# Optimization experiments

Hardware: AMD Instinct MI355X
Metric: run time of the kernel (lower is better)

## Reference

```python
"""Hybrid conditioned decoder trunk: one inference step for a prompt group and a sample group.

Layer i uses token mixer (i mod 3): 0 = chunked causal gMLP spatial gating, 1 = Conformer
convolution module, 2 = multi-head latent attention (MLA, compressed latent KV + decoupled
rotary key). Every layer (post-norm DeepNorm + adaLN conditioning):
  s1, a1, g1, s2, a2, g2 = split(silu(c) @ ada_w[i] + ada_b[i])
  x <- LN(ALPHA * x + g1 * mixer(x * (1 + a1) + s1))
  x <- LN(ALPHA * x + g2 * SwiGLU(x * (1 + a2) + s2))

Inputs:
  x_prompt    (BATCH, SEQ, D_MODEL)        positions 0..SEQ-1
  x_sample    (DEC_BATCH, DEC_SEQ, D_MODEL) positions PAST_LEN..PAST_LEN+DEC_SEQ-1
  cache_ckv   (N_MLA_LAYERS, N_POOL, PAGE_SIZE, MLA_KV_RANK)  paged normalised latent rows
  cache_krope (N_MLA_LAYERS, N_POOL, PAGE_SIZE, MLA_ROPE)     paged rotated decoupled keys
  state_conv  (N_CONV_LAYERS, DEC_BATCH, CONV_WIDTH-1, D_MODEL) last GLU output rows
  page_table  (DEC_BATCH, N_PAGES) int32, N_PAGES = PAST_LEN // PAGE_SIZE
  c_prompt (BATCH, D_MODEL), c_sample (DEC_BATCH, D_MODEL), then weights.
Returns the tuple:
  y_prompt          (BATCH, SEQ, D_MODEL)
  y_sample          (DEC_BATCH, DEC_SEQ, D_MODEL)
  new_ckv_prompt    (N_MLA_LAYERS, BATCH, SEQ, MLA_KV_RANK)
  new_krope_prompt  (N_MLA_LAYERS, BATCH, SEQ, MLA_ROPE)
  new_ckv_sample    (N_MLA_LAYERS, DEC_BATCH, DEC_SEQ, MLA_KV_RANK)
  new_krope_sample  (N_MLA_LAYERS, DEC_BATCH, DEC_SEQ, MLA_ROPE)
  new_conv_prompt   (N_CONV_LAYERS, BATCH, CONV_WIDTH-1, D_MODEL)
  new_conv_sample   (N_CONV_LAYERS, DEC_BATCH, CONV_WIDTH-1, D_MODEL)
  new_gmlp_v_sample (N_GMLP_LAYERS, DEC_BATCH, DEC_SEQ, GMLP_DIM)  first rows of the new chunk
"""
import jax, jax.numpy as jnp
from jax import lax

D_MODEL = 1024
BATCH = 4
SEQ = 4096
DEPTH = 4
DEC_BATCH = 128
DEC_SEQ = 8
PAST_LEN = 8192
PAGE_SIZE = 128

N_MIXERS = 3
N_GMLP_LAYERS = (DEPTH + 2) // 3
N_CONV_LAYERS = (DEPTH + 1) // 3
N_MLA_LAYERS = DEPTH // 3

ALPHA = (2.0 * DEPTH) ** 0.25
BETA = (8.0 * DEPTH) ** -0.25
LN_EPS = 1e-5
RMS_EPS = 1e-6

GMLP_DIM = 2 * D_MODEL
GMLP_GROUPS = 8
GMLP_CHUNK = 128

CONV_WIDTH = 31

MLA_HEADS = 8
MLA_Q_RANK = 384
MLA_KV_RANK = 256
MLA_NOPE = 128
MLA_ROPE = 64
MLA_V = 128
ROPE_THETA = 10000.0
Q_BLOCK = 128
MLA_SCALE = (MLA_NOPE + MLA_ROPE) ** -0.5

FFN_DIM = ((8 * D_MODEL + 3 * 256 - 1) // (3 * 256)) * 256


def layer_norm(x, g, b):
    xf = x.astype(jnp.float32)
    mu = jnp.mean(xf, -1, keepdims=True)
    var = jnp.mean(jnp.square(xf - mu), -1, keepdims=True)
    return ((xf - mu) * lax.rsqrt(var + LN_EPS)).astype(x.dtype) * g + b


def rms_norm(x, g):
    xf = x.astype(jnp.float32)
    return (xf * lax.rsqrt(jnp.mean(jnp.square(xf), -1, keepdims=True) + RMS_EPS)).astype(x.dtype) * g


def rope(x, pos):
    half = x.shape[-1] // 2
    inv = ROPE_THETA ** (-jnp.arange(half, dtype=jnp.float32) / half)
    ang = pos.astype(jnp.float32)[:, None] * inv[None, :]
    cos = jnp.cos(ang)[None, :, None, :].astype(x.dtype)
    sin = jnp.sin(ang)[None, :, None, :].astype(x.dtype)
    x1, x2 = x[..., :half], x[..., half:]
    return jnp.concatenate([x1 * cos - x2 * sin, x2 * cos + x1 * sin], -1)


def adaln(c, w, b):
    m = (jax.nn.silu(c) @ w + b).reshape(c.shape[0], 6, 1, D_MODEL)
    return m[:, 0], m[:, 1], m[:, 2], m[:, 3], m[:, 4], m[:, 5]


def swiglu_ffn(h, wg, wu, wd):
    return (jax.nn.silu(h @ wg) * (h @ wu)) @ wd


def gmlp_mixer(h, w_in, ln_g, ln_b, w_s, b_s, w_out):
    bsz, t, _ = h.shape
    z = jax.nn.gelu(h @ w_in, approximate=False)
    u, v = z[..., :GMLP_DIM], z[..., GMLP_DIM:]
    v = layer_norm(v, ln_g, ln_b)
    l = min(t, GMLP_CHUNK)
    n = t // l
    cg = GMLP_DIM // GMLP_GROUPS
    causal = jnp.tril(jnp.ones((l, l), dtype=bool))
    w = jnp.where(causal[None], w_s[:, :l, :l], 0)
    vc = v.reshape(bsz, n, l, GMLP_GROUPS, cg)
    mixed = jnp.einsum('gts,bnsgc->bntgc', w, vc) + b_s[:, :l].T[None, None, :, :, None]
    y = (u * mixed.reshape(bsz, t, GMLP_DIM)) @ w_out
    return y, v


def conv_module(h, ctx, w_pw1, b_pw1, w_dw, b_dw, ln_g, ln_b, w_pw2, b_pw2):
    a = h @ w_pw1 + b_pw1
    a = a[..., :D_MODEL] * jax.nn.sigmoid(a[..., D_MODEL:])
    full = jnp.concatenate([ctx, a], 1)
    y = lax.conv_general_dilated(full, w_dw[:, None, :], window_strides=(1,), padding='VALID',
                                 dimension_numbers=('NWC', 'WIO', 'NWC'),
                                 feature_group_count=D_MODEL) + b_dw
    y = jax.nn.silu(layer_norm(y, ln_g, ln_b))
    return y @ w_pw2 + b_pw2, full[:, -(CONV_WIDTH - 1):]


def mla_project(h, pos, w_down, g_q, g_kv, w_uq, w_uk):
    bsz, t, _ = h.shape
    d = h @ w_down
    q_lat = rms_norm(d[..., :MLA_Q_RANK], g_q)
    ckv = rms_norm(d[..., MLA_Q_RANK:MLA_Q_RANK + MLA_KV_RANK], g_kv)
    kr = rope(d[..., MLA_Q_RANK + MLA_KV_RANK:][:, :, None, :], pos)[:, :, 0]
    q = (q_lat @ w_uq).reshape(bsz, t, MLA_HEADS, MLA_NOPE + MLA_ROPE)
    q_abs = jnp.einsum('bthn,chn->bthc', q[..., :MLA_NOPE], w_uk)
    q_rope = rope(q[..., MLA_NOPE:], pos)
    return q_abs, q_rope, ckv, kr


def mla_out(ctx, w_uv, w_o):
    bsz, t = ctx.shape[:2]
    o = jnp.einsum('bthc,chv->bthv', ctx, w_uv).reshape(bsz, t, MLA_HEADS * MLA_V)
    return o @ w_o


def mla_prompt_attend(q_abs, q_rope, ckv, kr):
    bsz, t = q_abs.shape[:2]
    nb = t // Q_BLOCK
    qa = q_abs.reshape(bsz, nb, Q_BLOCK, MLA_HEADS, MLA_KV_RANK).swapaxes(0, 1)
    qr = q_rope.reshape(bsz, nb, Q_BLOCK, MLA_HEADS, MLA_ROPE).swapaxes(0, 1)
    key_pos = jnp.arange(t)

    def block(args):
        qa_b, qr_b, start = args
        s = (jnp.einsum('bqhc,bkc->bhqk', qa_b, ckv)
             + jnp.einsum('bqhr,bkr->bhqk', qr_b, kr)).astype(jnp.float32) * MLA_SCALE
        q_pos = start + jnp.arange(Q_BLOCK)
        s = jnp.where(key_pos[None, :] <= q_pos[:, None], s, -jnp.inf)
        p = jax.nn.softmax(s, -1).astype(ckv.dtype)
        return jnp.einsum('bhqk,bkc->bqhc', p, ckv)

    ctx = lax.map(block, (qa, qr, jnp.arange(nb) * Q_BLOCK))
    return ctx.swapaxes(0, 1).reshape(bsz, t, MLA_HEADS, MLA_KV_RANK)


def mla_sample_attend(q_abs, q_rope, ckv_new, kr_new, ckv_past, kr_past):
    t = q_abs.shape[1]
    p_len = ckv_past.shape[1]
    s_past = (jnp.einsum('bqhc,bkc->bhqk', q_abs, ckv_past)
              + jnp.einsum('bqhr,bkr->bhqk', q_rope, kr_past)).astype(jnp.float32) * MLA_SCALE
    s_new = (jnp.einsum('bqhc,bkc->bhqk', q_abs, ckv_new)
             + jnp.einsum('bqhr,bkr->bhqk', q_rope, kr_new)).astype(jnp.float32) * MLA_SCALE
    s_new = jnp.where(jnp.tril(jnp.ones((t, t), dtype=bool)), s_new, -jnp.inf)
    p = jax.nn.softmax(jnp.concatenate([s_past, s_new], -1), -1).astype(ckv_new.dtype)
    return (jnp.einsum('bhqk,bkc->bqhc', p[..., :p_len], ckv_past)
            + jnp.einsum('bhqk,bkc->bqhc', p[..., p_len:], ckv_new))


def setup_inputs(seed: int = 0) -> dict:
    key = jax.random.key(seed)
    ks = iter(jax.random.split(key, 48))
    f32 = jnp.float32

    def nrm(shape, scale):
        return jax.random.normal(next(ks), shape, f32) * scale

    def gain(shape):
        return 1.0 + nrm(shape, 0.01)

    n_pages = PAST_LEN // PAGE_SIZE
    n_pool = (DEC_BATCH * n_pages * 5) // 4
    d = D_MODEL
    inputs = {}
    inputs['x_prompt'] = nrm((BATCH, SEQ, d), 1.0)
    inputs['x_sample'] = nrm((DEC_BATCH, DEC_SEQ, d), 1.0)
    inputs['cache_ckv'] = nrm((N_MLA_LAYERS, n_pool, PAGE_SIZE, MLA_KV_RANK), 1.0)
    inputs['cache_krope'] = nrm((N_MLA_LAYERS, n_pool, PAGE_SIZE, MLA_ROPE), 1.0)
    inputs['state_conv'] = nrm((N_CONV_LAYERS, DEC_BATCH, CONV_WIDTH - 1, d), 0.5)
    perm = jax.random.permutation(next(ks), n_pool)[:DEC_BATCH * n_pages]
    inputs['page_table'] = perm.reshape(DEC_BATCH, n_pages).astype(jnp.int32)
    inputs['c_prompt'] = nrm((BATCH, d), 1.0)
    inputs['c_sample'] = nrm((DEC_BATCH, d), 1.0)
    inputs['ada_w'] = nrm((DEPTH, d, 6 * d), d ** -0.5)
    inputs['ada_b'] = nrm((DEPTH, 6 * d), 0.01)
    inputs['ln_mix_g'] = gain((DEPTH, d))
    inputs['ln_mix_b'] = nrm((DEPTH, d), 0.01)
    inputs['ln_ffn_g'] = gain((DEPTH, d))
    inputs['ln_ffn_b'] = nrm((DEPTH, d), 0.01)
    inputs['ffn_w_gate'] = nrm((DEPTH, d, FFN_DIM), d ** -0.5)
    inputs['ffn_w_up'] = nrm((DEPTH, d, FFN_DIM), d ** -0.5 * BETA)
    inputs['ffn_w_down'] = nrm((DEPTH, FFN_DIM, d), FFN_DIM ** -0.5 * BETA)
    inputs['gmlp_w_in'] = nrm((N_GMLP_LAYERS, d, 2 * GMLP_DIM), d ** -0.5)
    inputs['gmlp_ln_g'] = gain((N_GMLP_LAYERS, GMLP_DIM))
    inputs['gmlp_ln_b'] = nrm((N_GMLP_LAYERS, GMLP_DIM), 0.01)
    inputs['gmlp_w_s'] = nrm((N_GMLP_LAYERS, GMLP_GROUPS, GMLP_CHUNK, GMLP_CHUNK), GMLP_CHUNK ** -0.5)
    inputs['gmlp_b_s'] = 1.0 + nrm((N_GMLP_LAYERS, GMLP_GROUPS, GMLP_CHUNK), 0.1)
    inputs['gmlp_w_out'] = nrm((N_GMLP_LAYERS, GMLP_DIM, d), GMLP_DIM ** -0.5 * BETA)
    inputs['conv_w_pw1'] = nrm((N_CONV_LAYERS, d, 2 * d), d ** -0.5)
    inputs['conv_b_pw1'] = nrm((N_CONV_LAYERS, 2 * d), 0.01)
    inputs['conv_w_dw'] = nrm((N_CONV_LAYERS, CONV_WIDTH, d), CONV_WIDTH ** -0.5)
    inputs['conv_b_dw'] = nrm((N_CONV_LAYERS, d), 0.01)
    inputs['conv_ln_g'] = gain((N_CONV_LAYERS, d))
    inputs['conv_ln_b'] = nrm((N_CONV_LAYERS, d), 0.01)
    inputs['conv_w_pw2'] = nrm((N_CONV_LAYERS, d, d), d ** -0.5 * BETA)
    inputs['conv_b_pw2'] = nrm((N_CONV_LAYERS, d), 0.01)
    inputs['mla_w_down'] = nrm((N_MLA_LAYERS, d, MLA_Q_RANK + MLA_KV_RANK + MLA_ROPE), d ** -0.5)
    inputs['mla_g_q'] = gain((N_MLA_LAYERS, MLA_Q_RANK))
    inputs['mla_g_kv'] = gain((N_MLA_LAYERS, MLA_KV_RANK))
    inputs['mla_w_uq'] = nrm((N_MLA_LAYERS, MLA_Q_RANK, MLA_HEADS * (MLA_NOPE + MLA_ROPE)), MLA_Q_RANK ** -0.5)
    inputs['mla_w_uk'] = nrm((N_MLA_LAYERS, MLA_KV_RANK, MLA_HEADS, MLA_NOPE), MLA_KV_RANK ** -0.5)
    inputs['mla_w_uv'] = nrm((N_MLA_LAYERS, MLA_KV_RANK, MLA_HEADS, MLA_V), MLA_KV_RANK ** -0.5 * BETA)
    inputs['mla_w_o'] = nrm((N_MLA_LAYERS, MLA_HEADS * MLA_V, d), (MLA_HEADS * MLA_V) ** -0.5 * BETA)
    return inputs


def reference(x_prompt, x_sample, cache_ckv, cache_krope, state_conv, page_table, c_prompt, c_sample,
              ada_w, ada_b, ln_mix_g, ln_mix_b, ln_ffn_g, ln_ffn_b, ffn_w_gate, ffn_w_up, ffn_w_down,
              gmlp_w_in, gmlp_ln_g, gmlp_ln_b, gmlp_w_s, gmlp_b_s, gmlp_w_out,
              conv_w_pw1, conv_b_pw1, conv_w_dw, conv_b_dw, conv_ln_g, conv_ln_b, conv_w_pw2, conv_b_pw2,
              mla_w_down, mla_g_q, mla_g_kv, mla_w_uq, mla_w_uk, mla_w_uv, mla_w_o):
    dec_b = x_sample.shape[0]
    past_len = page_table.shape[1] * cache_ckv.shape[2]
    pos_p = jnp.arange(x_prompt.shape[1])
    pos_s = past_len + jnp.arange(x_sample.shape[1])
    xp, xs = x_prompt, x_sample
    ckv_p_rows, kr_p_rows, ckv_s_rows, kr_s_rows = [], [], [], []
    conv_p_states, conv_s_states, gmlp_v_rows = [], [], []
    for i in range(DEPTH):
        kind, j = i % N_MIXERS, i // N_MIXERS
        sh1p, sc1p, g1p, sh2p, sc2p, g2p = adaln(c_prompt, ada_w[i], ada_b[i])
        sh1s, sc1s, g1s, sh2s, sc2s, g2s = adaln(c_sample, ada_w[i], ada_b[i])
        hp = xp * (1 + sc1p) + sh1p
        hs = xs * (1 + sc1s) + sh1s
        if kind == 0:
            op, _ = gmlp_mixer(hp, gmlp_w_in[j], gmlp_ln_g[j], gmlp_ln_b[j], gmlp_w_s[j], gmlp_b_s[j], gmlp_w_out[j])
            os_, v_s = gmlp_mixer(hs, gmlp_w_in[j], gmlp_ln_g[j], gmlp_ln_b[j], gmlp_w_s[j], gmlp_b_s[j], gmlp_w_out[j])
            gmlp_v_rows.append(v_s)
        elif kind == 1:
            ctx0 = jnp.zeros((xp.shape[0], CONV_WIDTH - 1, D_MODEL), xp.dtype)
            op, st_p = conv_module(hp, ctx0, conv_w_pw1[j], conv_b_pw1[j], conv_w_dw[j], conv_b_dw[j],
                                   conv_ln_g[j], conv_ln_b[j], conv_w_pw2[j], conv_b_pw2[j])
            os_, st_s = conv_module(hs, state_conv[j], conv_w_pw1[j], conv_b_pw1[j], conv_w_dw[j], conv_b_dw[j],
                                    conv_ln_g[j], conv_ln_b[j], conv_w_pw2[j], conv_b_pw2[j])
            conv_p_states.append(st_p)
            conv_s_states.append(st_s)
        else:
            qa, qr, ckv, kr = mla_project(hp, pos_p, mla_w_down[j], mla_g_q[j], mla_g_kv[j], mla_w_uq[j], mla_w_uk[j])
            op = mla_out(mla_prompt_attend(qa, qr, ckv, kr), mla_w_uv[j], mla_w_o[j])
            ckv_p_rows.append(ckv)
            kr_p_rows.append(kr)
            qa, qr, ckv, kr = mla_project(hs, pos_s, mla_w_down[j], mla_g_q[j], mla_g_kv[j], mla_w_uq[j], mla_w_uk[j])
            ckv_past = cache_ckv[j, page_table].reshape(dec_b, past_len, MLA_KV_RANK)
            kr_past = cache_krope[j, page_table].reshape(dec_b, past_len, MLA_ROPE)
            os_ = mla_out(mla_sample_attend(qa, qr, ckv, kr, ckv_past, kr_past), mla_w_uv[j], mla_w_o[j])
            ckv_s_rows.append(ckv)
            kr_s_rows.append(kr)
        xp = layer_norm(ALPHA * xp + g1p * op, ln_mix_g[i], ln_mix_b[i])
        xs = layer_norm(ALPHA * xs + g1s * os_, ln_mix_g[i], ln_mix_b[i])
        fp = swiglu_ffn(xp * (1 + sc2p) + sh2p, ffn_w_gate[i], ffn_w_up[i], ffn_w_down[i])
        fs = swiglu_ffn(xs * (1 + sc2s) + sh2s, ffn_w_gate[i], ffn_w_up[i], ffn_w_down[i])
        xp = layer_norm(ALPHA * xp + g2p * fp, ln_ffn_g[i], ln_ffn_b[i])
        xs = layer_norm(ALPHA * xs + g2s * fs, ln_ffn_g[i], ln_ffn_b[i])
    return (xp, xs, jnp.stack(ckv_p_rows), jnp.stack(kr_p_rows), jnp.stack(ckv_s_rows), jnp.stack(kr_s_rows),
            jnp.stack(conv_p_states), jnp.stack(conv_s_states), jnp.stack(gmlp_v_rows))
```

## Files before the change

### kernel.hip

```cpp
#include <hip/hip_runtime.h>
#include <cstdio>
#include <cstdint>
#include <cmath>
namespace pg8 {
#define PG8_LAS __attribute__((address_space(3)))
typedef unsigned short bf16_t;
typedef short bf16x8 __attribute__((ext_vector_type(8)));
typedef float f32x4 __attribute__((ext_vector_type(4)));
typedef unsigned u32x4 __attribute__((ext_vector_type(4)));
constexpr int BM = 256, BK = 64, HALF = 128, HTB = HALF * BK * 2  , STAGE_BYTES = 8 * HTB, NXCD = 8, WGM = 8;

__host__ __device__ __forceinline__ int lds_byte(int r, int c) { const int st = (r >> 4) * 2 + (c >> 5), rr = r & 15, cc = c & 31, ob = rr * 64 + cc * 2; return st * 1024 + (ob ^ (((ob >> 9) & 1) << 5)); }
__host__ __device__ __forceinline__ void stage_rc(int b, int& R, int& C) { const int st = b / 1024, sb = b % 1024, swz = sb ^ (((sb >> 9) & 1) << 5); R = (st >> 1) * 16 + swz / 64; C = (st & 1) * 32 + (swz % 64) / 2; }
__host__ __device__ __forceinline__ int perm32(int rho) { const int n = rho >> 4, i = rho & 15; return 8 * (i >> 2) + 4 * n + (i & 3); }

struct Unit { int pm, pn; };
struct Gemm { const bf16_t* A; const bf16_t* Bt; int M, N, K; };

struct StaticOrder {
    int nM, nN, nwg, G, c;
    __host__ __device__ void init(int M, int N, int G_, int c_) { nM = M / BM; nN = N / BM; nwg = nM * nN; G = G_; c = c_; }
    __host__ __device__ bool next(int i, Unit& u) const {
        const long L = (long)i * G + c; if (L >= nwg) return false;
        int wgid = (int)L; { const int q = nwg / NXCD, r = nwg % NXCD, xcd = wgid % NXCD, off = wgid / NXCD; wgid = (xcd < r ? xcd * (q + 1) : r * (q + 1) + (xcd - r) * q) + off; }
        const int nig = WGM * nN, gid = wgid / nig, fm = gid * WGM, gsz = (nM - fm) < WGM ? (nM - fm) : WGM;
        u.pm = fm + ((wgid % nig) % gsz); u.pn = (wgid % nig) / gsz; return true;
    }
    __device__ __forceinline__ void a_ready(const Unit&) const {}
    __device__ __forceinline__ void done(const Unit&) const {}
};

__device__ __forceinline__ unsigned cvt_pk_bf16(float lo, float hi) { unsigned r; asm volatile("v_cvt_pk_bf16_f32 %0, %1, %2" : "=v"(r) : "v"(lo), "v"(hi)); return r; }
typedef float f32x2 __attribute__((ext_vector_type(2)));
__device__ __forceinline__ f32x2 gelu_pk(f32x2 v) {
    const f32x2 av = __builtin_elementwise_abs(v), d = av * 0.2316418882f + 1.0f;
    f32x2 t; t.x = __builtin_amdgcn_rcpf(d.x); t.y = __builtin_amdgcn_rcpf(d.y);
    f32x2 q = t * 0.5307027145f + (-0.7265760135f); q = q * t + 0.7107068705f; q = q * t + (-0.142248368f); q = q * t + 0.127414796f; q = q * t;
    const f32x2 s = (v * v) * (-0.72134752044f);
    f32x2 e; e.x = __builtin_amdgcn_exp2f(s.x); e.y = __builtin_amdgcn_exp2f(s.y);
    const f32x2 m = v * (q * e), r = v - m;
    f32x2 o; o.x = v.x < 0.f ? m.x : r.x; o.y = v.y < 0.f ? m.y : r.y; return o;
}

constexpr int NP_ROWS = 16384, NS_ROWS = 1024, M_ROWS = NP_ROWS + NS_ROWS, NCOND = 132, DM = 1024;
constexpr float DN_ALPHA = 1.681792830507429f;
__device__ __forceinline__ int cond_of(int row) { return row < NP_ROWS ? (row >> 12) : 4 + ((row - NP_ROWS) >> 3); }
__device__ __forceinline__ int posidx_of(int row) { return row < NP_ROWS ? (row & 4095) : 4096 + ((row - NP_ROWS) & 7); }
__device__ __forceinline__ float silu_f(float g) { return g * __builtin_amdgcn_rcpf(1.0f + __builtin_amdgcn_exp2f(-1.4426950408889634f * g)); }
__device__ __forceinline__ float sigm_f(float g) { return __builtin_amdgcn_rcpf(1.0f + __builtin_amdgcn_exp2f(-1.4426950408889634f * g)); }


struct EpiGmlpIn {
    static constexpr bool PERM = true, AFTER_DRAIN = false;
    bf16_t* U; bf16_t* V; f32x2* stats;
    __device__ __forceinline__ void operator()(const f32x4 (&acc)[2][2][4][2], const Unit& u, int wr, int wc, int fr, int fq) const {
        const int row0 = u.pm * BM + wr * 64 + fr; const bool isv = u.pn >= 8;
        bf16_t* base = isv ? V : U; const int col0 = (isv ? (u.pn - 8) : u.pn) * BM + wc * 32 + 8 * fq;
#pragma unroll
        for (int ai = 0; ai < 2; ++ai)
#pragma unroll
            for (int m = 0; m < 4; ++m) { const int row = row0 + ai * HALF + m * 16; bf16_t* rowp = base + (size_t)row * 2048 + col0; float s = 0.f, ss = 0.f;
#pragma unroll
                for (int bj = 0; bj < 2; ++bj) { const f32x4 v0 = acc[ai][bj][m][0], v1 = acc[ai][bj][m][1];
                    const f32x2 a = gelu_pk((f32x2){v0[0], v0[1]}), b = gelu_pk((f32x2){v0[2], v0[3]}), c = gelu_pk((f32x2){v1[0], v1[1]}), d = gelu_pk((f32x2){v1[2], v1[3]});
                    s += ((a.x + a.y) + (b.x + b.y)) + ((c.x + c.y) + (d.x + d.y));
                    ss += ((a.x * a.x + a.y * a.y) + (b.x * b.x + b.y * b.y)) + ((c.x * c.x + c.y * c.y) + (d.x * d.x + d.y * d.y));
                    u32x4 w; w.x = cvt_pk_bf16(a.x, a.y); w.y = cvt_pk_bf16(b.x, b.y); w.z = cvt_pk_bf16(c.x, c.y); w.w = cvt_pk_bf16(d.x, d.y);
                    *(u32x4*)(rowp + bj * HALF) = w; }
                if (isv) { s += __shfl_xor(s, 16); s += __shfl_xor(s, 32); ss += __shfl_xor(ss, 16); ss += __shfl_xor(ss, 32);
                    if (fq == 0) stats[(size_t)row * 32 + (u.pn - 8) * 4 + wc] = (f32x2){s, ss}; } }
    }
};
struct EpiResid {
    static constexpr bool PERM = false, AFTER_DRAIN = false;
    const float* x; float* pre; const float* gate;
    const float* bias;
    __device__ __forceinline__ void operator()(const f32x4 (&acc)[2][2][4][2], const Unit& u, int wr, int wc, int fr, int fq) const {
        const int row0 = u.pm * BM + wr * 64 + fr, col0 = u.pn * BM + wc * 32 + 4 * fq;
        f32x4 bv[2][2];
#pragma unroll
        for (int bj = 0; bj < 2; ++bj)
#pragma unroll
            for (int n = 0; n < 2; ++n) bv[bj][n] = bias ? *(const f32x4*)(bias + col0 + bj * HALF + n * 16) : (f32x4){0.f, 0.f, 0.f, 0.f};
#pragma unroll
        for (int ai = 0; ai < 2; ++ai)
#pragma unroll
            for (int m = 0; m < 4; ++m) { const int row = row0 + ai * HALF + m * 16; const float* gp = gate + (size_t)cond_of(row) * 6144 + col0;
                const float* xp = x + (size_t)row * DM + col0; float* pp = pre + (size_t)row * DM + col0;
#pragma unroll
                for (int bj = 0; bj < 2; ++bj)
#pragma unroll
                    for (int n = 0; n < 2; ++n) { const int o = bj * HALF + n * 16; const f32x4 xv = *(const f32x4*)(xp + o), gv = *(const f32x4*)(gp + o);
                        *(f32x4*)(pp + o) = xv * DN_ALPHA + gv * (acc[ai][bj][m][n] + bv[bj][n]); } }
    }
};
struct EpiSwiglu {
    static constexpr bool PERM = true, AFTER_DRAIN = false;
    bf16_t* act;
    __device__ __forceinline__ void operator()(const f32x4 (&acc)[2][2][4][2], const Unit& u, int wr, int wc, int fr, int fq) const {
        const int row0 = u.pm * BM + wr * 64 + fr, col0 = u.pn * HALF + wc * 32 + 8 * fq;
#pragma unroll
        for (int ai = 0; ai < 2; ++ai)
#pragma unroll
            for (int m = 0; m < 4; ++m) { const int row = row0 + ai * HALF + m * 16; float o[8];
#pragma unroll
                for (int n = 0; n < 2; ++n)
#pragma unroll
                    for (int e = 0; e < 4; ++e) o[n * 4 + e] = silu_f(acc[ai][0][m][n][e]) * acc[ai][1][m][n][e];
                u32x4 w; w.x = cvt_pk_bf16(o[0], o[1]); w.y = cvt_pk_bf16(o[2], o[3]); w.z = cvt_pk_bf16(o[4], o[5]); w.w = cvt_pk_bf16(o[6], o[7]);
                *(u32x4*)(act + (size_t)row * 2816 + col0) = w; }
    }
};
struct EpiGlu {
    static constexpr bool PERM = true, AFTER_DRAIN = false;
    bf16_t* glu; const float* bias; float* st_p; float* st_s;
    __device__ __forceinline__ void operator()(const f32x4 (&acc)[2][2][4][2], const Unit& u, int wr, int wc, int fr, int fq) const {
        const int row0 = u.pm * BM + wr * 64 + fr, col0 = u.pn * HALF + wc * 32 + 8 * fq;
        f32x4 b0[2], b1[2];
#pragma unroll
        for (int n = 0; n < 2; ++n) { b0[n] = *(const f32x4*)(bias + col0 + 4 * n); b1[n] = *(const f32x4*)(bias + 1024 + col0 + 4 * n); }
#pragma unroll
        for (int ai = 0; ai < 2; ++ai)
#pragma unroll
            for (int m = 0; m < 4; ++m) { const int row = row0 + ai * HALF + m * 16; float o[8];
#pragma unroll
                for (int n = 0; n < 2; ++n)
#pragma unroll
                    for (int e = 0; e < 4; ++e) o[n * 4 + e] = (acc[ai][0][m][n][e] + b0[n][e]) * sigm_f(acc[ai][1][m][n][e] + b1[n][e]);
                u32x4 w; w.x = cvt_pk_bf16(o[0], o[1]); w.y = cvt_pk_bf16(o[2], o[3]); w.z = cvt_pk_bf16(o[4], o[5]); w.w = cvt_pk_bf16(o[6], o[7]);
                *(u32x4*)(glu + (size_t)row * DM + col0) = w;
                float* sp = nullptr;
                if (row < NP_ROWS) { const int t = row & 4095; if (t >= 4066) sp = st_p + ((size_t)(row >> 12) * 30 + (t - 4066)) * DM + col0; }
                else { const int s = row - NP_ROWS; sp = st_s + ((size_t)(s >> 3) * 30 + 22 + (s & 7)) * DM + col0; }
                if (sp) { *(f32x4*)sp = (f32x4){o[0], o[1], o[2], o[3]}; *(f32x4*)(sp + 4) = (f32x4){o[4], o[5], o[6], o[7]}; } }
    }
};
struct EpiF32 {
    static constexpr bool PERM = false, AFTER_DRAIN = false;
    float* C; int ldc;
    __device__ __forceinline__ void operator()(const f32x4 (&acc)[2][2][4][2], const Unit& u, int wr, int wc, int fr, int fq) const {
        const int row0 = u.pm * BM + wr * 64 + fr, col0 = u.pn * BM + wc * 32 + 4 * fq;
#pragma unroll
        for (int ai = 0; ai < 2; ++ai)
#pragma unroll
            for (int m = 0; m < 4; ++m) { float* rowp = C + (size_t)(row0 + ai * HALF + m * 16) * ldc + col0;
#pragma unroll
                for (int bj = 0; bj < 2; ++bj)
#pragma unroll
                    for (int n = 0; n < 2; ++n) *(f32x4*)(rowp + bj * HALF + n * 16) = acc[ai][bj][m][n]; }
    }
};
struct EpiQ {
    static constexpr bool PERM = true, AFTER_DRAIN = false;
    bf16_t* q; float qscale;
    __device__ __forceinline__ void operator()(const f32x4 (&acc)[2][2][4][2], const Unit& u, int wr, int wc, int fr, int fq) const {
        const int row0 = u.pm * BM + wr * 64 + fr, col0 = u.pn * BM + wc * 32 + 8 * fq;
#pragma unroll
        for (int ai = 0; ai < 2; ++ai)
#pragma unroll
            for (int m = 0; m < 4; ++m) { bf16_t* rowp = q + (size_t)(row0 + ai * HALF + m * 16) * 2560 + col0;
#pragma unroll
                for (int bj = 0; bj < 2; ++bj) { const f32x4 v0 = acc[ai][bj][m][0] * qscale, v1 = acc[ai][bj][m][1] * qscale;
                    u32x4 w; w.x = cvt_pk_bf16(v0[0], v0[1]); w.y = cvt_pk_bf16(v0[2], v0[3]); w.z = cvt_pk_bf16(v1[0], v1[1]); w.w = cvt_pk_bf16(v1[2], v1[3]);
                    *(u32x4*)(rowp + bj * HALF) = w; } }
    }
};
struct EpiAda {
    static constexpr bool PERM = false, AFTER_DRAIN = false;
    float* mod; const float* bias;
    __device__ __forceinline__ void operator()(const f32x4 (&acc)[2][2][4][2], const Unit& u, int wr, int wc, int fr, int fq) const {
        const int row0 = u.pm * BM + wr * 64 + fr, col0 = u.pn * BM + wc * 32 + 4 * fq;
#pragma unroll
        for (int ai = 0; ai < 2; ++ai)
#pragma unroll
            for (int m = 0; m < 4; ++m) { const int row = row0 + ai * HALF + m * 16; if (row < NCOND) {
#pragma unroll
                for (int bj = 0; bj < 2; ++bj)
#pragma unroll
                    for (int n = 0; n < 2; ++n) { const int col = col0 + bj * HALF + n * 16, l = col / 6144, c = col - l * 6144;
                        *(f32x4*)(mod + ((size_t)l * NCOND + row) * 6144 + c) = acc[ai][bj][m][n] + *(const f32x4*)(bias + col); } } }
    }
};
template <class Epi, class Sched, bool ALIGN_EPI = false, bool SP2 = false>
__device__ __forceinline__ void gemm_phase(PG8_LAS unsigned char* lds, const Gemm g, const Sched& S, const Epi& E) {
    const int tid = threadIdx.x, wid = __builtin_amdgcn_readfirstlane(tid >> 6), lane = tid & 63, wr = wid >> 2, wc = wid & 3, fr = lane & 15, fq = lane >> 4;
    const int K = g.K, nt = K / BK;
    unsigned voffA[2], voffB[2];
#pragma unroll
    for (int i = 0; i < 2; ++i) { int R, C; stage_rc(tid * 16 + i * 8192, R, C); const int Rb = Epi::PERM ? ((R & ~31) + perm32(R & 31)) : R;
        voffA[i] = (unsigned)(R * K + C) * 2u; voffB[i] = (unsigned)(Rb * K + C) * 2u; }
    const size_t kstep = (size_t)(BK * 2);
    const size_t hstep = (size_t)HALF * K * 2;
    const size_t tstep = 2 * hstep;
    const unsigned ldsw = (unsigned)wid * 1024u;
    const int aoff = lds_byte(wr * 64 + fr, fq * 8), boff = lds_byte(wc * 32 + fr, fq * 8);
#define PG8_SA(b, h) (((b) * 2 + (h)) * HTB)
#define PG8_SB(b, h) ((4 + (b) * 2 + (h)) * HTB)
#define PG8_STAGE(bufoff, gbase, voff) do { _Pragma("unroll") for (int _i = 0; _i < 2; ++_i) \
        __builtin_amdgcn_global_load_lds((const unsigned*)((const char*)(gbase) + (voff)[_i]), (PG8_LAS unsigned*)(lds + (bufoff) + ldsw + _i * 8192), 16, 0, 0); } while (0)
#define PG8_LDA(dst, b, h) do { _Pragma("unroll") for (int m = 0; m < 4; ++m) _Pragma("unroll") for (int k = 0; k < 2; ++k) dst[m][k] = *(const PG8_LAS bf16x8*)(lds + PG8_SA(b, h) + aoff + m * 2048 + k * 1024); } while (0)
#define PG8_LDB(dst, b, h) do { _Pragma("unroll") for (int n = 0; n < 2; ++n) _Pragma("unroll") for (int k = 0; k < 2; ++k) dst[n][k] = *(const PG8_LAS bf16x8*)(lds + PG8_SB(b, h) + boff + n * 2048 + k * 1024); } while (0)
#define PG8_MMA(ai, bj, At, Bt) do { __builtin_amdgcn_s_setprio(1); _Pragma("unroll") for (int m = 0; m < 4; ++m) _Pragma("unroll") for (int n = 0; n < 2; ++n) _Pragma("unroll") for (int k = 0; k < 2; ++k) \
        acc[ai][bj][m][n] = __builtin_amdgcn_mfma_f32_16x16x32_bf16(Bt[n][k], At[m][k], acc[ai][bj][m][n], 0, 0, 0); __builtin_amdgcn_s_setprio(0); } while (0)
#define PG8_WAIT_V(n) asm volatile("s_waitcnt vmcnt(" #n ")" ::: "memory")
#define PG8_WAIT_L(n) asm volatile("s_waitcnt lgkmcnt(" #n ")" ::: "memory")
#define PG8_BAR __builtin_amdgcn_s_barrier()
#define PG8_SCHED __builtin_amdgcn_sched_barrier(0)
    Unit cur, nxt; int ui = 0;
    if (!S.next(0, cur)) return;
    f32x4 acc[2][2][4][2];
#pragma unroll
    for (int a = 0; a < 2; ++a)
#pragma unroll
        for (int b = 0; b < 2; ++b)
#pragma unroll
            for (int m = 0; m < 4; ++m)
#pragma unroll
                for (int n = 0; n < 2; ++n) acc[a][b][m][n] = (f32x4){0.f, 0.f, 0.f, 0.f};
    bf16x8 At[4][2], B0[2][2], B1[2][2];
    const char* cA = (const char*)g.A + (size_t)cur.pm * tstep; const char* cB = (const char*)g.Bt + (size_t)cur.pn * tstep;
    S.a_ready(cur);
    if constexpr (SP2) {
        PG8_STAGE(PG8_SB(0, 0), cB, voffB); PG8_STAGE(PG8_SB(0, 1), cB + hstep, voffB); PG8_STAGE(PG8_SA(0, 0), cA, voffA); PG8_STAGE(PG8_SA(0, 1), cA + hstep, voffA);
        if (wr == 1) PG8_BAR;
        PG8_WAIT_V(2); PG8_BAR;
        PG8_STAGE(PG8_SB(1, 0), cB + kstep, voffB); PG8_STAGE(PG8_SA(1, 0), cA + kstep, voffA); PG8_STAGE(PG8_SB(1, 1), cB + hstep + kstep, voffB);
        PG8_WAIT_V(6); PG8_BAR;
    } else {
        PG8_STAGE(PG8_SB(0, 0), cB, voffB); PG8_STAGE(PG8_SA(0, 0), cA, voffA); PG8_STAGE(PG8_SB(0, 1), cB + hstep, voffB); PG8_STAGE(PG8_SA(0, 1), cA + hstep, voffA);
        if (wr == 1) PG8_BAR;
        PG8_WAIT_V(4); PG8_BAR;
        PG8_STAGE(PG8_SB(1, 0), cB + kstep, voffB); PG8_STAGE(PG8_SA(1, 0), cA + kstep, voffA); PG8_STAGE(PG8_SB(1, 1), cB + hstep + kstep, voffB);
        PG8_WAIT_V(6); PG8_BAR;
    }
    for (;;) {
        const bool has_next = S.next(ui + 1, nxt);
        const char* nA = has_next ? (const char*)g.A + (size_t)nxt.pm * tstep : cA; const char* nB = has_next ? (const char*)g.Bt + (size_t)nxt.pn * tstep : cB;
#pragma unroll 1
        for (int t = 0; t < nt; t += 2) {
            const bool last = (t == nt - 2);
            const char* a1 = cA + (size_t)(t + 1) * kstep;
            const char* a2 = last ? nA : cA + (size_t)(t + 2) * kstep; const char* b2 = last ? nB : cB + (size_t)(t + 2) * kstep;
            const char* a3 = a2 + kstep; const char* b3 = b2 + kstep;
            if (last && has_next) S.a_ready(nxt);
            if constexpr (SP2) {
            PG8_LDB(B0, 0, 0); PG8_LDB(B1, 0, 1); PG8_SCHED; PG8_LDA(At, 0, 0); PG8_STAGE(PG8_SA(1, 1), a1 + hstep, voffA);
            PG8_WAIT_V(8); PG8_WAIT_L(0); PG8_BAR; PG8_MMA(0, 0, At, B0); PG8_MMA(0, 1, At, B1); PG8_BAR; PG8_SCHED;
            PG8_LDA(At, 0, 1); PG8_STAGE(PG8_SB(0, 0), b2, voffB); PG8_STAGE(PG8_SB(0, 1), b2 + hstep, voffB); PG8_STAGE(PG8_SA(0, 0), a2, voffA);
            PG8_WAIT_V(8); PG8_WAIT_L(0); PG8_BAR; PG8_MMA(1, 0, At, B0); PG8_MMA(1, 1, At, B1); PG8_BAR; PG8_SCHED;
            PG8_LDB(B0, 1, 0); PG8_LDB(B1, 1, 1); PG8_SCHED; PG8_LDA(At, 1, 0); PG8_STAGE(PG8_SA(0, 1), a2 + hstep, voffA);
            PG8_WAIT_V(8); PG8_WAIT_L(0); PG8_BAR; PG8_MMA(0, 0, At, B0); PG8_MMA(0, 1, At, B1); PG8_BAR; PG8_SCHED;
            PG8_LDA(At, 1, 1); PG8_STAGE(PG8_SB(1, 0), b3, voffB); PG8_STAGE(PG8_SB(1, 1), b3 + hstep, voffB); PG8_STAGE(PG8_SA(1, 0), a3, voffA);
            PG8_WAIT_V(8); PG8_WAIT_L(0); PG8_BAR; PG8_MMA(1, 0, At, B0); PG8_MMA(1, 1, At, B1); PG8_BAR; PG8_SCHED;
            } else {
            PG8_LDB(B0, 0, 0); PG8_SCHED; PG8_LDA(At, 0, 0); PG8_STAGE(PG8_SA(1, 1), a1 + hstep, voffA);
            PG8_WAIT_L(8); PG8_BAR; PG8_WAIT_L(0); PG8_MMA(0, 0, At, B0); PG8_BAR; PG8_SCHED;
            PG8_LDB(B1, 0, 1); PG8_STAGE(PG8_SB(0, 0), b2, voffB);
            PG8_BAR; PG8_WAIT_L(0); PG8_MMA(0, 1, At, B1); PG8_BAR;
            PG8_LDA(At, 0, 1); PG8_STAGE(PG8_SA(0, 0), a2, voffA);
            PG8_BAR; PG8_WAIT_L(0); PG8_MMA(1, 0, At, B0); PG8_BAR; PG8_SCHED;
            PG8_STAGE(PG8_SB(0, 1), b2 + hstep, voffB);
            PG8_WAIT_V(6); PG8_BAR; PG8_MMA(1, 1, At, B1); PG8_BAR;
            PG8_LDB(B0, 1, 0); PG8_SCHED; PG8_LDA(At, 1, 0); PG8_STAGE(PG8_SA(0, 1), a2 + hstep, voffA);
            PG8_WAIT_L(8); PG8_BAR; PG8_WAIT_L(0); PG8_MMA(0, 0, At, B0); PG8_BAR; PG8_SCHED;
            PG8_LDB(B1, 1, 1); PG8_STAGE(PG8_SB(1, 0), b3, voffB);
            PG8_BAR; PG8_WAIT_L(0); PG8_MMA(0, 1, At, B1); PG8_BAR;
            PG8_LDA(At, 1, 1); PG8_STAGE(PG8_SA(1, 0), a3, voffA);
            PG8_BAR; PG8_WAIT_L(0); PG8_MMA(1, 0, At, B0); PG8_BAR; PG8_SCHED;
            PG8_STAGE(PG8_SB(1, 1), b3 + hstep, voffB);
            PG8_WAIT_V(6); PG8_BAR; PG8_MMA(1, 1, At, B1); PG8_BAR;
            }
        }
        if constexpr (ALIGN_EPI) { if (wr == 0) PG8_BAR; }
        if constexpr (!Epi::AFTER_DRAIN) { E(acc, cur, wr, wc, fr, fq); S.done(cur); }
        if (!has_next) break;
#pragma unroll
        for (int a = 0; a < 2; ++a)
#pragma unroll
            for (int b = 0; b < 2; ++b)
#pragma unroll
                for (int m = 0; m < 4; ++m)
#pragma unroll
                    for (int n = 0; n < 2; ++n) acc[a][b][m][n] = (f32x4){0.f, 0.f, 0.f, 0.f};
        cur = nxt; cA = nA; cB = nB; ++ui;
        if constexpr (ALIGN_EPI) { if (wr == 1) PG8_BAR; }
    }
    PG8_WAIT_V(0);
    if constexpr (!ALIGN_EPI) { if (wr == 0) PG8_BAR; }
    PG8_BAR;
    if constexpr (Epi::AFTER_DRAIN) { E.fused(acc, cur, wr, wc, fr, fq, lds, wid, lane); S.done(cur); }
#undef PG8_SA
#undef PG8_SB
#undef PG8_STAGE
#undef PG8_LDA
#undef PG8_LDB
#undef PG8_MMA
#undef PG8_WAIT_V
#undef PG8_WAIT_L
#undef PG8_BAR
#undef PG8_SCHED
}
}

using pg8::NP_ROWS; using pg8::NS_ROWS; using pg8::M_ROWS; using pg8::NCOND; using pg8::DM;
constexpr int NWAVES = 8, NTHR = 512;
constexpr int FF = 2816, GD = 2048, NLAYER = 4;
constexpr int NPH = 34;
#ifndef MK_N_LAUNCHES
#define MK_N_LAUNCHES 1
#endif
constexpr float LN_EPS = 1e-5f, RMS_EPS = 1e-6f;
constexpr float QSCALE = 0.07216878364870323f * 1.4426950408889634f;

constexpr size_t al256(size_t x) { return (x + 255) & ~(size_t)255; }
constexpr size_t WS_CTL = 0, CTL_ZERO_BYTES = 1u << 20;
constexpr size_t WS_WADA  = CTL_ZERO_BYTES;
constexpr size_t WS_WGU   = WS_WADA  + al256((size_t)24576 * 1024 * 2);
constexpr size_t SZ_WGU   = (size_t)5632 * 1024 * 2;
constexpr size_t WS_WDN   = WS_WGU   + 4 * SZ_WGU;
constexpr size_t SZ_WDN   = (size_t)1024 * 2816 * 2;
constexpr size_t WS_WIN   = WS_WDN   + 4 * SZ_WDN;
constexpr size_t SZ_WIN   = (size_t)4096 * 1024 * 2;
constexpr size_t WS_WOUT  = WS_WIN   + 2 * SZ_WIN;
constexpr size_t SZ_WOUT  = (size_t)1024 * 2048 * 2;
constexpr size_t WS_WPW1  = WS_WOUT  + 2 * SZ_WOUT;
constexpr size_t WS_WPW2  = WS_WPW1  + (size_t)2048 * 1024 * 2;
constexpr size_t WS_WDOWN = WS_WPW2  + (size_t)1024 * 1024 * 2;
constexpr size_t WS_WQC   = WS_WDOWN + (size_t)768 * 1024 * 2;
constexpr size_t WS_WVO   = WS_WQC   + (size_t)2560 * 384 * 2;
constexpr size_t WS_AADA  = WS_WVO   + (size_t)1024 * 2048 * 2;
constexpr size_t WS_MOD   = WS_AADA  + (size_t)256 * 1024 * 2;
constexpr size_t WS_ROPE  = WS_MOD   + al256((size_t)4 * 132 * 6144 * 4);
constexpr size_t WS_XRES  = WS_ROPE  + al256((size_t)4104 * 32 * 8);
constexpr size_t WS_PRE   = WS_XRES  + (size_t)M_ROWS * 1024 * 4;
constexpr size_t WS_HBUF  = WS_PRE   + (size_t)M_ROWS * 1024 * 4;
constexpr size_t WS_U     = WS_HBUF  + (size_t)M_ROWS * 1024 * 2;
constexpr size_t WS_V     = WS_U     + (size_t)M_ROWS * 2048 * 2;
constexpr size_t WS_STATS = WS_V     + (size_t)M_ROWS * 2048 * 2;
constexpr size_t WS_ACT   = WS_STATS + (size_t)M_ROWS * 32 * 8;
constexpr size_t WS_GLU   = WS_ACT   + (size_t)M_ROWS * 2816 * 2;
constexpr size_t WS_CONVO = WS_GLU   + (size_t)M_ROWS * 1024 * 2;
constexpr size_t WS_DPROJ = WS_CONVO + (size_t)M_ROWS * 1024 * 2;
constexpr size_t WS_QLAT  = WS_DPROJ + (size_t)M_ROWS * 768 * 4;
constexpr size_t WS_Q     = WS_QLAT  + (size_t)M_ROWS * 384 * 2;
constexpr size_t WS_KC    = WS_Q     + (size_t)M_ROWS * 2560 * 2;
constexpr size_t WS_CTX   = WS_KC    + (size_t)M_ROWS * 320 * 2;
constexpr size_t WS_PARTO = WS_CTX   + (size_t)M_ROWS * 2048 * 2;
constexpr size_t WS_PARTML= WS_PARTO + (size_t)128 * 2 * 64 * 256 * 4;
constexpr size_t WS_END   = WS_PARTML + (size_t)128 * 2 * 64 * 2 * 4;
constexpr int CW_TMO = 0, CW_BAR = 4096;

constexpr size_t O_Y = 0, O_CKV_P = (size_t)M_ROWS * 1024, O_KR_P = O_CKV_P + (size_t)NP_ROWS * 256, O_CKV_S = O_KR_P + (size_t)NP_ROWS * 64, O_KR_S = O_CKV_S + (size_t)NS_ROWS * 256,
                 O_CONV_P = O_KR_S + (size_t)NS_ROWS * 64, O_CONV_S = O_CONV_P + (size_t)4 * 30 * 1024, O_GV = O_CONV_S + (size_t)128 * 30 * 1024, O_END = O_GV + (size_t)2 * 128 * 8 * 2048;

constexpr int RING_BYTES = 131072, MISC_OFF = RING_BYTES + 320, LDS_BYTES = 147456;

#define GAS __attribute__((address_space(1)))
#define LAS __attribute__((address_space(3)))
typedef unsigned short bf16;
typedef unsigned v4u __attribute__((ext_vector_type(4)));
typedef unsigned v2u __attribute__((ext_vector_type(2)));
typedef float f32x4 __attribute__((ext_vector_type(4)));
typedef float f32x2 __attribute__((ext_vector_type(2)));
typedef short bf16x8 __attribute__((ext_vector_type(8)));
typedef short v4i16 __attribute__((ext_vector_type(4)));
typedef GAS unsigned gu32;
#define RLX_AGENT __ATOMIC_RELAXED, __HIP_MEMORY_SCOPE_AGENT
__device__ __forceinline__ unsigned pk2(float lo, float hi) { return pg8::cvt_pk_bf16(lo, hi); }
__device__ __forceinline__ float bflo(unsigned w) { return __uint_as_float(w << 16); }
__device__ __forceinline__ float bfhi(unsigned w) { return __uint_as_float(w & 0xffff0000u); }
__device__ __forceinline__ float ex2(float x) { return __builtin_amdgcn_exp2f(x); }
__device__ __forceinline__ f32x4 mfma16(bf16x8 a, bf16x8 b, f32x4 c) { return __builtin_amdgcn_mfma_f32_16x16x32_bf16(a, b, c, 0, 0, 0); }
__device__ __forceinline__ v4i16 lds_tr(const LAS unsigned char* p) { return __builtin_amdgcn_ds_read_tr16_b64_v4i16((LAS v4i16*)p); }
__device__ __forceinline__ float wave_sum(float v) {
#pragma unroll
    for (int o = 1; o < 64; o <<= 1) v += __shfl_xor(v, o);
    return v;
}

#define XB_TMO      128
#define XB_XCNT(j)  (256  + 64 * (j))
#define XB_XSUB(j)  (1280 + 64 * (j))
#define XB_XGEN(j)  (2304 + 64 * (j))
#define XB_TOP      3328
#define XB_TOPGEN   3392
#define XCD_BAR_WORDS 3456
#define XB_SPIN_CAP (1u << 18)

__device__ __forceinline__ unsigned xb_ld(unsigned* p)              { return __hip_atomic_load(p, __ATOMIC_RELAXED, __HIP_MEMORY_SCOPE_AGENT); }
__device__ __forceinline__ unsigned xb_add(unsigned* p, unsigned v) { return __hip_atomic_fetch_add(p, v, __ATOMIC_RELAXED, __HIP_MEMORY_SCOPE_AGENT); }
__device__ __forceinline__ unsigned xb_xcc_id() { return (unsigned)__builtin_amdgcn_s_getreg((3 << 11) | 20) & 0xFu; }
#define XB_SPIN(cond, bar) do { unsigned _sp = 0; while (cond) { __builtin_amdgcn_s_sleep(1); \
    if ((++_sp & 255u) == 0u) { if (xb_ld(&(bar)[XB_TMO])) break; if (_sp > XB_SPIN_CAP) { atomicAdd(&(bar)[XB_TMO], 1u); break; } } } } while (0)

struct XcdBarrier {
    unsigned* bar; unsigned x;
    volatile LAS unsigned* st;
};

__device__ __forceinline__ XcdBarrier xcd_barrier_post(unsigned* bar, volatile LAS unsigned* st) {
    XcdBarrier b; b.bar = bar; b.x = xb_xcc_id(); b.st = st;
    if (threadIdx.x == 0) (void)xb_add(&bar[XB_XCNT(b.x)], 1u);
    return b;
}
__device__ __forceinline__ void xcd_barrier_complete(unsigned* bar, unsigned x, unsigned& nloc, unsigned& nx) {
    const unsigned G = gridDim.x * gridDim.y * gridDim.z;
    unsigned sum, cnt, mine, sp = 0u;
    for (;;) {
        sum = 0u; cnt = 0u; mine = 0u;
#pragma unroll
        for (unsigned j = 0; j < 16; ++j) { const unsigned c = xb_ld(&bar[XB_XCNT(j)]); sum += c; cnt += (c > 0u) ? 1u : 0u; mine = (j == x) ? c : mine; }
        if (sum == G) break;
        __builtin_amdgcn_s_sleep(1);
        if ((++sp & 255u) == 0u) { if (xb_ld(&bar[XB_TMO])) break; if (sp > XB_SPIN_CAP) { atomicAdd(&bar[XB_TMO], 1u); break; } }
    }
    nloc = mine > 0u ? mine : 1u; nx = cnt > 0u ? cnt : 1u;
}

__device__ __forceinline__ void xcd_barrier(const XcdBarrier& b) {
    asm volatile("s_waitcnt vmcnt(0)" ::: "memory");
    __syncthreads();
    if (threadIdx.x == 0) {
        unsigned* bar = b.bar;
        __builtin_amdgcn_s_waitcnt(0);
        unsigned nloc = b.st[0], nx = b.st[1];
        if (nloc == 0u) { xcd_barrier_complete(bar, b.x, nloc, nx); b.st[0] = nloc; b.st[1] = nx; }
        const unsigned old = xb_add(&bar[XB_XSUB(b.x)], 1u);
        const unsigned gen = old / nloc;
        if (old + 1u == (gen + 1u) * nloc) {
            __builtin_amdgcn_fence(__ATOMIC_RELEASE, "agent");
            asm volatile("s_waitcnt vmcnt(0)" ::: "memory");
            const unsigned og = xb_add(&bar[XB_TOP], 1u);
            const unsigned tg = og / nx;
            if (og + 1u == (tg + 1u) * nx) xb_add(&bar[XB_TOPGEN], 1u);
            else XB_SPIN(xb_ld(&bar[XB_TOPGEN]) == tg, bar);
            __builtin_amdgcn_fence(__ATOMIC_ACQUIRE, "agent");
            xb_add(&bar[XB_XGEN(b.x)], 1u);
            asm volatile("s_waitcnt vmcnt(0)" ::: "memory");
        } else {
            XB_SPIN(xb_ld(&bar[XB_XGEN(b.x)]) == gen, bar);
            __builtin_amdgcn_fence(__ATOMIC_ACQUIRE, "agent");
            asm volatile("s_waitcnt vmcnt(0)" ::: "memory");
        }
    }
    __syncthreads();
}

struct Frame {
    LAS unsigned char* lds;
    int tid, lane, wave, G;
    float* out; unsigned char* ws;
};
struct Args { const float* in[38]; float* out; unsigned char* ws; int ph_lo, ph_hi, li, pad; };
#define WSP(T, off) ((T*)(F.ws + (off)))

__device__ __forceinline__ void tr_item(const float* W, int ldw, int coff, int K, int Ncols, bf16* WT, int mode, int hf, int roff, int item, int lane, LAS float* scr) {
    const int nblk = Ncols / 32, kb = item / nblk, nb = item % nblk, k0 = 64 * kb, n0 = 32 * nb;
#pragma unroll 8
    for (int i = 0; i < 32; ++i) { const int kk = 2 * i + (lane >> 5); scr[kk * 33 + (lane & 31)] = W[(size_t)(k0 + kk) * ldw + coff + n0 + (lane & 31)]; }
    asm volatile("s_waitcnt lgkmcnt(0)" ::: "memory");
    const int c = lane & 7;
#pragma unroll
    for (int j = 0; j < 4; ++j) { const int n = (lane >> 3) + 8 * j; const LAS float* s = scr + (8 * c) * 33 + n; const int ng = n0 + n;
        const int drow = roff + (mode ? (256 * (ng >> 7) + 128 * hf + (ng & 127)) : ng);
        v4u o; o.x = pk2(s[0 * 33], s[1 * 33]); o.y = pk2(s[2 * 33], s[3 * 33]); o.z = pk2(s[4 * 33], s[5 * 33]); o.w = pk2(s[6 * 33], s[7 * 33]);
        *(v4u*)(WT + (size_t)drow * K + k0 + 8 * c) = o; }
    asm volatile("s_waitcnt lgkmcnt(0)" ::: "memory");
}
__device__ __forceinline__ void p0_prologue(Frame& F, const Args& A) {
    LAS float* scr = (LAS float*)(F.lds + F.wave * 16384);
    const int gw = blockIdx.x * NWAVES + F.wave, NGW = F.G * NWAVES;
    constexpr int I_ADA = 16 * 192, I_GU = 16 * 88, I_DN = 44 * 32, I_IN = 16 * 128, I_OUT = 32 * 32, I_PW1 = 16 * 32, I_PW2 = 16 * 32, I_DOWN = 16 * 22;
    constexpr int NITEMS = 4 * I_ADA + 4 * (2 * I_GU + I_DN) + 2 * (I_IN + I_OUT) + 2 * I_PW1 + I_PW2 + I_DOWN;
    for (int it = gw; it < NITEMS; it += NGW) {
        int r = it; bool done = false;
#pragma unroll
        for (int l = 0; l < 4; ++l) { if (!done && r < I_ADA) { tr_item(A.in[8] + (size_t)l * 1024 * 6144, 6144, 0, 1024, 6144, WSP(bf16, WS_WADA), 0, 0, l * 6144, r, F.lane, scr); done = true; } r -= I_ADA; }
#pragma unroll
        for (int l = 0; l < 4; ++l) {
            if (!done && r >= 0 && r < I_GU) { tr_item(A.in[14] + (size_t)l * 1024 * FF, FF, 0, 1024, FF, WSP(bf16, WS_WGU + l * SZ_WGU), 1, 0, 0, r, F.lane, scr); done = true; } r -= I_GU;
            if (!done && r >= 0 && r < I_GU) { tr_item(A.in[15] + (size_t)l * 1024 * FF, FF, 0, 1024, FF, WSP(bf16, WS_WGU + l * SZ_WGU), 1, 1, 0, r, F.lane, scr); done = true; } r -= I_GU;
            if (!done && r >= 0 && r < I_DN) { tr_item(A.in[16] + (size_t)l * FF * 1024, 1024, 0, FF, 1024, WSP(bf16, WS_WDN + l * SZ_WDN), 0, 0, 0, r, F.lane, scr); done = true; } r -= I_DN; }
#pragma unroll
        for (int j = 0; j < 2; ++j) {
            if (!done && r >= 0 && r < I_IN) { tr_item(A.in[17] + (size_t)j * 1024 * 4096, 4096, 0, 1024, 4096, WSP(bf16, WS_WIN + j * SZ_WIN), 0, 0, 0, r, F.lane, scr); done = true; } r -= I_IN;
            if (!done && r >= 0 && r < I_OUT) { tr_item(A.in[22] + (size_t)j * 2048 * 1024, 1024, 0, 2048, 1024, WSP(bf16, WS_WOUT + j * SZ_WOUT), 0, 0, 0, r, F.lane, scr); done = true; } r -= I_OUT; }
        if (!done && r >= 0 && r < I_PW1) { tr_item(A.in[23], 2048, 0, 1024, 1024, WSP(bf16, WS_WPW1), 1, 0, 0, r, F.lane, scr); done = true; } r -= I_PW1;
        if (!done && r >= 0 && r < I_PW1) { tr_item(A.in[23], 2048, 1024, 1024, 1024, WSP(bf16, WS_WPW1), 1, 1, 0, r, F.lane, scr); done = true; } r -= I_PW1;
        if (!done && r >= 0 && r < I_PW2) { tr_item(A.in[29], 1024, 0, 1024, 1024, WSP(bf16, WS_WPW2), 0, 0, 0, r, F.lane, scr); done = true; } r -= I_PW2;
        if (!done && r >= 0 && r < I_DOWN) { tr_item(A.in[31], 704, 0, 1024, 704, WSP(bf16, WS_WDOWN), 0, 0, 0, r, F.lane, scr); done = true; }
    }
    const size_t gt = (size_t)blockIdx.x * NTHR + F.tid, NGT = (size_t)F.G * NTHR;
    for (size_t i = gt; i < (size_t)64 * 1024 / 8; i += NGT) *(v4u*)(WSP(bf16, WS_WDOWN) + (size_t)704 * 1024 + i * 8) = (v4u){0u, 0u, 0u, 0u};
    for (size_t i = gt; i < (size_t)256 * 1024 / 4; i += NGT) { const int r = (int)(i >> 8), c4 = (int)(i & 255) * 4; v2u o = (v2u){0u, 0u};
        if (r < NCOND) { const f32x4 v = r < 4 ? *(const f32x4*)(A.in[6] + (size_t)r * 1024 + c4) : *(const f32x4*)(A.in[7] + (size_t)(r - 4) * 1024 + c4);
            o.x = pk2(pg8::silu_f(v[0]), pg8::silu_f(v[1])); o.y = pk2(pg8::silu_f(v[2]), pg8::silu_f(v[3])); }
        *(v2u*)(WSP(bf16, WS_AADA) + (size_t)r * 1024 + c4) = o; }
    for (size_t i = gt; i < (size_t)4104 * 32; i += NGT) { const int pi = (int)(i >> 5), d = (int)(i & 31); const double pos = pi < 4096 ? (double)pi : (double)(8192 + pi - 4096);
        const double inv = exp2(-(double)d * (13.287712379549449 / 32.0)); const double ang = pos * inv; double sn, cs; sincos(ang, &sn, &cs);
        WSP(f32x2, WS_ROPE)[i] = (f32x2){(float)cs, (float)sn}; }
    for (size_t i = gt; i < (size_t)2560 * 384; i += NGT) { const int n = (int)(i / 384), r = (int)(i % 384); float acc = 0.f;
        if (n < 2048) { const int h = n >> 8, c = n & 255; const f32x4* a = (const f32x4*)(A.in[34] + (size_t)r * 1536 + h * 192); const f32x4* b = (const f32x4*)(A.in[35] + ((size_t)c * 8 + h) * 128);
#pragma unroll 8
            for (int k = 0; k < 32; ++k) { const f32x4 x = a[k], y = b[k]; acc += (x[0] * y[0] + x[1] * y[1]) + (x[2] * y[2] + x[3] * y[3]); } }
        else { acc = A.in[34][(size_t)r * 1536 + ((n - 2048) >> 6) * 192 + 128 + ((n - 2048) & 63)]; }
        WSP(bf16, WS_WQC)[i] = (bf16)(pk2(acc, 0.f) & 0xffffu); }
    for (size_t i = gt; i < (size_t)2048 * 1024; i += NGT) { const int k = (int)(i >> 10), d = (int)(i & 1023), h = k >> 8, c = k & 255; float acc = 0.f;
        const float* a = A.in[36] + ((size_t)c * 8 + h) * 128; const float* b = A.in[37] + (size_t)h * 128 * 1024 + d;
#pragma unroll 8
        for (int v = 0; v < 128; ++v) acc += a[v] * b[(size_t)v * 1024];
        WSP(bf16, WS_WVO)[(size_t)d * 2048 + k] = (bf16)(pk2(acc, 0.f) & 0xffffu); }
    for (size_t i = gt; i < (size_t)128 * 22 * 256; i += NGT) { const int b = (int)(i / (22 * 256)), rem = (int)(i % (22 * 256));
        *(f32x4*)(F.out + O_CONV_S + (size_t)b * 30 * 1024 + (size_t)rem * 4) = *(const f32x4*)(A.in[4] + ((size_t)b * 30 + 8) * 1024 + (size_t)rem * 4); }
}

__device__ __forceinline__ const float* xrow_in(Frame& F, const Args& A, int row) { return row < NP_ROWS ? A.in[0] + (size_t)row * 1024 : A.in[1] + (size_t)(row - NP_ROWS) * 1024; }
__device__ __forceinline__ void p2_first_h(Frame& F, const Args& A) {
    const int gw = blockIdx.x * NWAVES + F.wave, NGW = F.G * NWAVES;
    const float* mod = WSP(const float, WS_MOD);
    for (int row = gw; row < M_ROWS; row += NGW) { const float* xr = xrow_in(F, A, row); const float* mp = mod + (size_t)pg8::cond_of(row) * 6144;
#pragma unroll
        for (int j = 0; j < 4; ++j) { const int c = 4 * F.lane + 256 * j; const f32x4 v = *(const f32x4*)(xr + c), sh = *(const f32x4*)(mp + c), sc = *(const f32x4*)(mp + 1024 + c);
            *(f32x4*)(WSP(float, WS_XRES) + (size_t)row * 1024 + c) = v; const f32x4 h = v * (sc + 1.0f) + sh;
            *(v2u*)(WSP(bf16, WS_HBUF) + (size_t)row * 1024 + c) = (v2u){pk2(h[0], h[1]), pk2(h[2], h[3])}; } }
}
__device__ __forceinline__ void ln_phase(Frame& F, const float* g, const float* b, float* xout, const float* modp) {
    const int gw = blockIdx.x * NWAVES + F.wave, NGW = F.G * NWAVES;
    const float* pre = WSP(const float, WS_PRE);
    for (int row = gw; row < M_ROWS; row += NGW) { f32x4 v[4]; float s = 0.f;
#pragma unroll
        for (int j = 0; j < 4; ++j) { v[j] = *(const f32x4*)(pre + (size_t)row * 1024 + 4 * F.lane + 256 * j); s += (v[j][0] + v[j][1]) + (v[j][2] + v[j][3]); }
        const float mean = wave_sum(s) * (1.f / 1024.f); float s2 = 0.f;
#pragma unroll
        for (int j = 0; j < 4; ++j) { v[j] = v[j] - mean; s2 += (v[j][0] * v[j][0] + v[j][1] * v[j][1]) + (v[j][2] * v[j][2] + v[j][3] * v[j][3]); }
        const float rstd = 1.0f / sqrtf(wave_sum(s2) * (1.f / 1024.f) + LN_EPS);
        const float* mp = modp ? modp + (size_t)pg8::cond_of(row) * 6144 : nullptr;
#pragma unroll
        for (int j = 0; j < 4; ++j) { const int c = 4 * F.lane + 256 * j; const f32x4 x = v[j] * rstd * *(const f32x4*)(g + c) + *(const f32x4*)(b + c);
            *(f32x4*)(xout + (size_t)row * 1024 + c) = x;
            if (mp) { const f32x4 h = x * (*(const f32x4*)(mp + 1024 + c) + 1.0f) + *(const f32x4*)(mp + c);
                *(v2u*)(WSP(bf16, WS_HBUF) + (size_t)row * 1024 + c) = (v2u){pk2(h[0], h[1]), pk2(h[2], h[3])}; } } }
}

constexpr int VSTR = 544, WSTR = 272, SP_V = 0, SP_W = 128 * VSTR, SP_ST = SP_W + 128 * WSTR;
__device__ __forceinline__ void spatial_phase(Frame& F, const Args& A, int j) {
    const float* lng = A.in[18] + (size_t)j * GD; const float* lnb = A.in[19] + (size_t)j * GD; const float* ws = A.in[20] + (size_t)j * 8 * 128 * 128; const float* bs = A.in[21] + (size_t)j * 8 * 128;
    bf16* U = WSP(bf16, WS_U); const bf16* V = WSP(const bf16, WS_V); const f32x2* stats = WSP(const f32x2, WS_STATS);
    float* gv_out = F.out + O_GV + (size_t)j * 1024 * 2048;
    const int fr = F.lane & 15, fq = F.lane >> 4;
    LAS f32x2* rst = (LAS f32x2*)(F.lds + SP_ST);
    for (int u = blockIdx.x; u < 136 * 8; u += F.G) { const int chunk = u >> 3, g = u & 7, row0 = chunk * 128; const bool smp = chunk >= 128;
        if (F.tid < 128) { const f32x2* sp = stats + (size_t)(row0 + F.tid) * 32; float s = 0.f, ss = 0.f;
#pragma unroll 8
            for (int k = 0; k < 32; ++k) { const f32x2 p = sp[k]; s += p.x; ss += p.y; }
            const float mean = s * (1.f / 2048.f), var = fmaxf(ss * (1.f / 2048.f) - mean * mean, 0.f); rst[F.tid] = (f32x2){mean, 1.0f / sqrtf(var + LN_EPS)}; }
#pragma unroll
        for (int i = 0; i < 4; ++i) { const int cid = F.tid + 512 * i, t = cid >> 4, s0 = (cid & 15) * 8; float w[8];
            if (!smp) { const f32x4 a = *(const f32x4*)(ws + ((size_t)g * 128 + t) * 128 + s0), b = *(const f32x4*)(ws + ((size_t)g * 128 + t) * 128 + s0 + 4);
#pragma unroll
                for (int e = 0; e < 4; ++e) { w[e] = (s0 + e <= t) ? a[e] : 0.f; w[4 + e] = (s0 + 4 + e <= t) ? b[e] : 0.f; } }
            else { const int tt = t & 7; const bool blk = (t >> 3) == (s0 >> 3); const f32x4 a = *(const f32x4*)(ws + ((size_t)g * 128 + tt) * 128), b = *(const f32x4*)(ws + ((size_t)g * 128 + tt) * 128 + 4);
#pragma unroll
                for (int e = 0; e < 4; ++e) { w[e] = (blk && e <= tt) ? a[e] : 0.f; w[4 + e] = (blk && 4 + e <= tt) ? b[e] : 0.f; } }
            *(LAS v4u*)(F.lds + SP_W + t * WSTR + s0 * 2) = (v4u){pk2(w[0], w[1]), pk2(w[2], w[3]), pk2(w[4], w[5]), pk2(w[6], w[7])}; }
        __syncthreads();
#pragma unroll
        for (int i = 0; i < 8; ++i) { const int cid = F.tid + 512 * i, r = cid >> 5, c8 = (cid & 31) * 8; const int col = g * 256 + c8;
            const v4u raw = *(const v4u*)(V + (size_t)(row0 + r) * 2048 + col); const f32x2 st = rst[r];
            const f32x4 g0 = *(const f32x4*)(lng + col), g1 = *(const f32x4*)(lng + col + 4), b0 = *(const f32x4*)(lnb + col), b1 = *(const f32x4*)(lnb + col + 4);
            float x[8] = {bflo(raw.x), bfhi(raw.x), bflo(raw.y), bfhi(raw.y), bflo(raw.z), bfhi(raw.z), bflo(raw.w), bfhi(raw.w)};
#pragma unroll
            for (int e = 0; e < 4; ++e) { x[e] = (x[e] - st.x) * st.y * g0[e] + b0[e]; x[4 + e] = (x[4 + e] - st.x) * st.y * g1[e] + b1[e]; }
            *(LAS v4u*)(F.lds + SP_V + r * VSTR + c8 * 2) = (v4u){pk2(x[0], x[1]), pk2(x[2], x[3]), pk2(x[4], x[5]), pk2(x[6], x[7])};
            if (smp) { float* op = gv_out + (size_t)(row0 - NP_ROWS + r) * 2048 + col; *(f32x4*)op = (f32x4){x[0], x[1], x[2], x[3]}; *(f32x4*)(op + 4) = (f32x4){x[4], x[5], x[6], x[7]}; } }
        __syncthreads();
        bf16x8 af[2][4];
#pragma unroll
        for (int ct = 0; ct < 2; ++ct)
#pragma unroll
            for (int ks = 0; ks < 4; ++ks) { const LAS unsigned char* p0 = F.lds + SP_V + (32 * ks + 8 * fq + (fr >> 2)) * VSTR + (32 * F.wave + 16 * ct) * 2 + 8 * (fr & 3);
                const v4i16 lo = lds_tr(p0), hi = lds_tr(p0 + 4 * VSTR); af[ct][ks] = (bf16x8){lo[0], lo[1], lo[2], lo[3], hi[0], hi[1], hi[2], hi[3]}; }
#pragma unroll
        for (int tt = 0; tt < 8; ++tt) { f32x4 acc[2] = {(f32x4){0.f, 0.f, 0.f, 0.f}, (f32x4){0.f, 0.f, 0.f, 0.f}};
#pragma unroll
            for (int ks = 0; ks <= (tt >> 1); ++ks) { const bf16x8 bfr = *(const LAS bf16x8*)(F.lds + SP_W + (16 * tt + fr) * WSTR + (32 * ks + 8 * fq) * 2);
                acc[0] = mfma16(af[0][ks], bfr, acc[0]); acc[1] = mfma16(af[1][ks], bfr, acc[1]); }
            const int t = 16 * tt + fr; const float bias = bs[g * 128 + (smp ? (t & 7) : t)];
#pragma unroll
            for (int ct = 0; ct < 2; ++ct) { bf16* up = U + (size_t)(row0 + t) * 2048 + g * 256 + 32 * F.wave + 16 * ct + 4 * fq; const v2u uu = *(const v2u*)up;
                *(v2u*)up = (v2u){pk2(bflo(uu.x) * (acc[ct][0] + bias), bfhi(uu.x) * (acc[ct][1] + bias)), pk2(bflo(uu.y) * (acc[ct][2] + bias), bfhi(uu.y) * (acc[ct][3] + bias))}; } }
        __syncthreads();
    }
}

__device__ __forceinline__ void dwconv_phase(Frame& F, const Args& A) {
    const int gw = blockIdx.x * NWAVES + F.wave, NGW = F.G * NWAVES;
    const bf16* glu = WSP(const bf16, WS_GLU); bf16* co = WSP(bf16, WS_CONVO);
    const float* wdw = A.in[25]; const float* bdw = A.in[26]; const float* lg = A.in[27]; const float* lb = A.in[28]; const float* stc = A.in[4];
    const int c0 = 16 * F.lane;
    for (int row = gw; row < M_ROWS; row += NGW) { float y[16];
#pragma unroll
        for (int e = 0; e < 16; e += 4) { const f32x4 bb = *(const f32x4*)(bdw + c0 + e); y[e] = bb[0]; y[e + 1] = bb[1]; y[e + 2] = bb[2]; y[e + 3] = bb[3]; }
        const bool smp = row >= NP_ROWS; const int t = smp ? ((row - NP_ROWS) & 7) : (row & 4095); const int sb = smp ? ((row - NP_ROWS) >> 3) : 0;
        for (int k = 0; k < 31; ++k) { float x[16]; bool have = true;
            if (!smp) { const int tp = t - 30 + k; if (tp < 0) have = false; else { const v4u a = *(const v4u*)(glu + (size_t)(row - 30 + k) * 1024 + c0), b = *(const v4u*)(glu + (size_t)(row - 30 + k) * 1024 + c0 + 8);
                    x[0] = bflo(a.x); x[1] = bfhi(a.x); x[2] = bflo(a.y); x[3] = bfhi(a.y); x[4] = bflo(a.z); x[5] = bfhi(a.z); x[6] = bflo(a.w); x[7] = bfhi(a.w);
                    x[8] = bflo(b.x); x[9] = bfhi(b.x); x[10] = bflo(b.y); x[11] = bfhi(b.y); x[12] = bflo(b.z); x[13] = bfhi(b.z); x[14] = bflo(b.w); x[15] = bfhi(b.w); } }
            else { const int idx = t + k; if (idx < 30) { const float* sp = stc + ((size_t)sb * 30 + idx) * 1024 + c0;
#pragma unroll
                    for (int e = 0; e < 16; e += 4) { const f32x4 q = *(const f32x4*)(sp + e); x[e] = q[0]; x[e + 1] = q[1]; x[e + 2] = q[2]; x[e + 3] = q[3]; } }
                else { const size_t gr = (size_t)NP_ROWS + sb * 8 + (idx - 30); const v4u a = *(const v4u*)(glu + gr * 1024 + c0), b = *(const v4u*)(glu + gr * 1024 + c0 + 8);
                    x[0] = bflo(a.x); x[1] = bfhi(a.x); x[2] = bflo(a.y); x[3] = bfhi(a.y); x[4] = bflo(a.z); x[5] = bfhi(a.z); x[6] = bflo(a.w); x[7] = bfhi(a.w);
                    x[8] = bflo(b.x); x[9] = bfhi(b.x); x[10] = bflo(b.y); x[11] = bfhi(b.y); x[12] = bflo(b.z); x[13] = bfhi(b.z); x[14] = bflo(b.w); x[15] = bfhi(b.w); } }
            if (have) {
#pragma unroll
                for (int e = 0; e < 16; e += 4) { const f32x4 w = *(const f32x4*)(wdw + (size_t)k * 1024 + c0 + e); y[e] += w[0] * x[e]; y[e + 1] += w[1] * x[e + 1]; y[e + 2] += w[2] * x[e + 2]; y[e + 3] += w[3] * x[e + 3]; } } }
        float s = 0.f;
#pragma unroll
        for (int e = 0; e < 16; ++e) s += y[e];
        const float mean = wave_sum(s) * (1.f / 1024.f); float s2 = 0.f;
#pragma unroll
        for (int e = 0; e < 16; ++e) { y[e] -= mean; s2 += y[e] * y[e]; }
        const float rstd = 1.0f / sqrtf(wave_sum(s2) * (1.f / 1024.f) + LN_EPS);
        unsigned o[8];
#pragma unroll
        for (int e = 0; e < 16; e += 2) { const float a = pg8::silu_f(y[e] * rstd * lg[c0 + e] + lb[c0 + e]), b = pg8::silu_f(y[e + 1] * rstd * lg[c0 + e + 1] + lb[c0 + e + 1]); o[e >> 1] = pk2(a, b); }
        *(v4u*)(co + (size_t)row * 1024 + c0) = (v4u){o[0], o[1], o[2], o[3]}; *(v4u*)(co + (size_t)row * 1024 + c0 + 8) = (v4u){o[4], o[5], o[6], o[7]}; }
}

__device__ __forceinline__ void mla_post_phase(Frame& F, const Args& A) {
    const int gw = blockIdx.x * NWAVES + F.wave, NGW = F.G * NWAVES;
    const float* dp = WSP(const float, WS_DPROJ); const float* gq = A.in[32]; const float* gkv = A.in[33]; const f32x2* rope = WSP(const f32x2, WS_ROPE);
    bf16* qlat = WSP(bf16, WS_QLAT); bf16* kc = WSP(bf16, WS_KC);
    for (int row = gw; row < M_ROWS; row += NGW) { const float* d = dp + (size_t)row * 768;
        float q[6]; float s = 0.f;
#pragma unroll
        for (int i = 0; i < 6; ++i) { q[i] = d[F.lane + 64 * i]; s += q[i] * q[i]; }
        const float rq = 1.0f / sqrtf(wave_sum(s) * (1.f / 384.f) + RMS_EPS);
#pragma unroll
        for (int i = 0; i < 6; ++i) qlat[(size_t)row * 384 + F.lane + 64 * i] = (bf16)(pk2(q[i] * rq * gq[F.lane + 64 * i], 0.f) & 0xffffu);
        const f32x4 c = *(const f32x4*)(d + 384 + 4 * F.lane); const float s2 = (c[0] * c[0] + c[1] * c[1]) + (c[2] * c[2] + c[3] * c[3]);
        const float rk = 1.0f / sqrtf(wave_sum(s2) * (1.f / 256.f) + RMS_EPS);
        const f32x4 ck = c * rk * *(const f32x4*)(gkv + 4 * F.lane);
        float* ockv = row < NP_ROWS ? F.out + O_CKV_P + (size_t)row * 256 : F.out + O_CKV_S + (size_t)(row - NP_ROWS) * 256;
        *(f32x4*)(ockv + 4 * F.lane) = ck; *(v2u*)(kc + (size_t)row * 320 + 4 * F.lane) = (v2u){pk2(ck[0], ck[1]), pk2(ck[2], ck[3])};
        if (F.lane < 32) { const float x1 = d[640 + F.lane], x2 = d[672 + F.lane]; const f32x2 cs = rope[(size_t)pg8::posidx_of(row) * 32 + F.lane];
            const float o1 = x1 * cs.x - x2 * cs.y, o2 = x2 * cs.x + x1 * cs.y;
            float* okr = row < NP_ROWS ? F.out + O_KR_P + (size_t)row * 64 : F.out + O_KR_S + (size_t)(row - NP_ROWS) * 64;
            okr[F.lane] = o1; okr[32 + F.lane] = o2;
            kc[(size_t)row * 320 + 256 + F.lane] = (bf16)(pk2(o1, 0.f) & 0xffffu); kc[(size_t)row * 320 + 288 + F.lane] = (bf16)(pk2(o2, 0.f) & 0xffffu); } }
}

constexpr int KSTR = 656, KIMG = 64 * KSTR;
template <int NKT>
__device__ __forceinline__ void attn_core(const LAS unsigned char* imgw, const bf16x8 (&qf)[10], f32x4 (&o)[16], float& m, float& l, int fr, int fq, bool domask, int key0, int limit) {
    f32x4 s[NKT];
#pragma unroll
    for (int kt = 0; kt < NKT; ++kt) { s[kt] = (f32x4){0.f, 0.f, 0.f, 0.f}; bf16x8 kf[10];
#pragma unroll
        for (int ks = 0; ks < 10; ++ks) kf[ks] = *(const LAS bf16x8*)(imgw + (16 * kt + fr) * KSTR + ks * 64 + fq * 16);
#pragma unroll
        for (int ks = 0; ks < 10; ++ks) s[kt] = mfma16(kf[ks], qf[ks], s[kt]);
        __builtin_amdgcn_sched_barrier(0); }
    if (domask) {
#pragma unroll
        for (int kt = 0; kt < NKT; ++kt)
#pragma unroll
            for (int i = 0; i < 4; ++i) if (key0 + 16 * kt + 4 * fq + i > limit) s[kt][i] = -1e30f; }
    float mx = s[0][0];
#pragma unroll
    for (int kt = 0; kt < NKT; ++kt)
#pragma unroll
        for (int i = 0; i < 4; ++i) mx = fmaxf(mx, s[kt][i]);
    mx = fmaxf(mx, __shfl_xor(mx, 16)); mx = fmaxf(mx, __shfl_xor(mx, 32));
    const float mn = fmaxf(m, mx), alpha = ex2(m - mn); m = mn; float ps = 0.f;
#pragma unroll
    for (int kt = 0; kt < NKT; ++kt)
#pragma unroll
        for (int i = 0; i < 4; ++i) { const float p = s[kt][i] <= -1e29f ? 0.f : ex2(s[kt][i] - mn); s[kt][i] = p; ps += p; }
    l = l * alpha + ps;
#pragma unroll
    for (int c = 0; c < 16; ++c) o[c] = o[c] * alpha;
#pragma unroll
    for (int k2 = 0; k2 < NKT / 2; ++k2) { v4u pw; pw.x = pk2(s[2 * k2][0], s[2 * k2][1]); pw.y = pk2(s[2 * k2][2], s[2 * k2][3]); pw.z = pk2(s[2 * k2 + 1][0], s[2 * k2 + 1][1]); pw.w = pk2(s[2 * k2 + 1][2], s[2 * k2 + 1][3]);
        const bf16x8 pf = __builtin_bit_cast(bf16x8, pw);
        const LAS unsigned char* vb = imgw + (32 * k2 + 4 * fq + (fr >> 2)) * KSTR + 8 * (fr & 3);
#pragma unroll
        for (int c4 = 0; c4 < 16; c4 += 4) { v4i16 lo[4], hi[4];
#pragma unroll
            for (int c = 0; c < 4; ++c) { lo[c] = lds_tr(vb + (c4 + c) * 32); hi[c] = lds_tr(vb + 16 * KSTR + (c4 + c) * 32); }
#pragma unroll
            for (int c = 0; c < 4; ++c) o[c4 + c] = mfma16((bf16x8){lo[c][0], lo[c][1], lo[c][2], lo[c][3], hi[c][0], hi[c][1], hi[c][2], hi[c][3]}, pf, o[c4 + c]);
            __builtin_amdgcn_sched_barrier(0); } }
}
__device__ __forceinline__ void load_qfrags(bf16x8 (&qf)[10], const bf16* qrow, int head, int fq, const f32x2* ropetab, int posidx) {
#pragma unroll
    for (int ks = 0; ks < 8; ++ks) qf[ks] = *(const bf16x8*)(qrow + head * 256 + 32 * ks + 8 * fq);
    const v4u a = *(const v4u*)(qrow + 2048 + head * 64 + 8 * fq), b = *(const v4u*)(qrow + 2048 + head * 64 + 32 + 8 * fq);
    const f32x2* tb = ropetab + (size_t)posidx * 32 + 8 * fq;
    const unsigned aw[4] = {a.x, a.y, a.z, a.w}, bw[4] = {b.x, b.y, b.z, b.w}; unsigned o1[4], o2[4];
#pragma unroll
    for (int e = 0; e < 4; ++e) { const f32x2 c0 = tb[2 * e], c1 = tb[2 * e + 1]; const float x1l = bflo(aw[e]), x1h = bfhi(aw[e]), x2l = bflo(bw[e]), x2h = bfhi(bw[e]);
        o1[e] = pk2(x1l * c0.x - x2l * c0.y, x1h * c1.x - x2h * c1.y); o2[e] = pk2(x2l * c0.x + x1l * c0.y, x2h * c1.x + x1h * c1.y); }
    qf[8] = __builtin_bit_cast(bf16x8, (v4u){o1[0], o1[1], o1[2], o1[3]}); qf[9] = __builtin_bit_cast(bf16x8, (v4u){o2[0], o2[1], o2[2], o2[3]});
}
__device__ __forceinline__ void attn_prompt_unit(Frame& F, int b, int qb) {
    const int fr = F.lane & 15, fq = F.lane >> 4, q0 = 16 * qb, NT = (q0 + 16 + 63) >> 6; const size_t rowbase = (size_t)b * 4096;
    const bf16* Q = WSP(const bf16, WS_Q); const bf16* KC = WSP(const bf16, WS_KC); bf16* CTX = WSP(bf16, WS_CTX);
    bf16x8 qf[10]; load_qfrags(qf, Q + (rowbase + q0 + fr) * 2560, F.wave, fq, WSP(const f32x2, WS_ROPE), q0 + fr);
    f32x4 o[16];
#pragma unroll
    for (int c = 0; c < 16; ++c) o[c] = (f32x4){0.f, 0.f, 0.f, 0.f};
    float m = -1e30f, l = 0.f;
    v4u st[5];
#define PLOAD(T) do { _Pragma("unroll") for (int i = 0; i < 5; ++i) { const int cid = F.tid + 512 * i, r = cid / 40, ch = cid % 40; st[i] = *(const v4u*)(KC + (rowbase + 64 * (T) + r) * 320 + ch * 8); } } while (0)
#define PSTORE(buf) do { _Pragma("unroll") for (int i = 0; i < 5; ++i) { const int cid = F.tid + 512 * i, r = cid / 40, ch = cid % 40; *(LAS v4u*)(F.lds + (buf) * KIMG + r * KSTR + ch * 16) = st[i]; } } while (0)
    PLOAD(0); PSTORE(0); __syncthreads();
    for (int T = 0; T < NT; ++T) {
        if (T + 1 < NT) PLOAD(T + 1);
        attn_core<4>(F.lds + (T & 1) * KIMG, qf, o, m, l, fr, fq, T == NT - 1, 64 * T, q0 + fr);
        if (T + 1 < NT) PSTORE((T + 1) & 1);
        __syncthreads();
    }
#undef PLOAD
#undef PSTORE
    float lt = l + __shfl_xor(l, 16); lt += __shfl_xor(lt, 32); const float inv = 1.0f / lt;
    bf16* op = CTX + (rowbase + q0 + fr) * 2048 + F.wave * 256 + 4 * fq;
#pragma unroll
    for (int c = 0; c < 16; ++c) *(v2u*)(op + 16 * c) = (v2u){pk2(o[c][0] * inv, o[c][1] * inv), pk2(o[c][2] * inv, o[c][3] * inv)};
}
__device__ __forceinline__ void attn_sample_unit(Frame& F, const Args& A, int b, int sp) {
    const int fr = F.lane & 15, fq = F.lane >> 4, j = F.wave & 3, kh = F.wave >> 2, head = 2 * j + (fr >> 3), tok = fr & 7;
    const bf16* Q = WSP(const bf16, WS_Q); const bf16* KC = WSP(const bf16, WS_KC);
    const float* cckv = A.in[2]; const float* ckr = A.in[3]; const int* ptab = (const int*)A.in[5] + b * 64 + 32 * sp;
    bf16x8 qf[10]; load_qfrags(qf, Q + ((size_t)NP_ROWS + b * 8 + tok) * 2560, head, fq, WSP(const f32x2, WS_ROPE), 4096 + tok);
    f32x4 o[16];
#pragma unroll
    for (int c = 0; c < 16; ++c) o[c] = (f32x4){0.f, 0.f, 0.f, 0.f};
    float m = -1e30f, l = 0.f;
    f32x4 sc[8], sk[2];
#define SLOAD(T) do { const size_t kr0 = (size_t)ptab[(T) >> 1] * 128 + ((T) & 1) * 64; \
        _Pragma("unroll") for (int i = 0; i < 8; ++i) { const int cid = F.tid + 512 * i; sc[i] = __builtin_nontemporal_load((const f32x4*)(cckv + (kr0 + (cid >> 6)) * 256 + (cid & 63) * 4)); } \
        _Pragma("unroll") for (int i = 0; i < 2; ++i) { const int cid = F.tid + 512 * i; sk[i] = __builtin_nontemporal_load((const f32x4*)(ckr + (kr0 + (cid >> 4)) * 64 + (cid & 15) * 4)); } } while (0)
#define SSTORE(buf) do { \
        _Pragma("unroll") for (int i = 0; i < 8; ++i) { const int cid = F.tid + 512 * i; *(LAS v2u*)(F.lds + (buf) * KIMG + (cid >> 6) * KSTR + (cid & 63) * 8) = (v2u){pk2(sc[i][0], sc[i][1]), pk2(sc[i][2], sc[i][3])}; } \
        _Pragma("unroll") for (int i = 0; i < 2; ++i) { const int cid = F.tid + 512 * i; *(LAS v2u*)(F.lds + (buf) * KIMG + (cid >> 4) * KSTR + 512 + (cid & 15) * 8) = (v2u){pk2(sk[i][0], sk[i][1]), pk2(sk[i][2], sk[i][3])}; } } while (0)
    SLOAD(0); SSTORE(0); __syncthreads();
    for (int T = 0; T < 64; ++T) {
        if (T + 1 < 64) SLOAD(T + 1);
        attn_core<2>(F.lds + (T & 1) * KIMG + 32 * kh * KSTR, qf, o, m, l, fr, fq, false, 0, 0);
        if (T + 1 < 64) SSTORE((T + 1) & 1);
        __syncthreads();
    }
#undef SLOAD
#undef SSTORE
    if (sp == 1) {
#pragma unroll
        for (int i = 0; i < 5; ++i) { const int cid = F.tid + 512 * i, r = cid / 40, ch = cid % 40; v4u v = (v4u){0u, 0u, 0u, 0u};
            if (r < 8) v = *(const v4u*)(KC + ((size_t)NP_ROWS + b * 8 + r) * 320 + ch * 8);
            *(LAS v4u*)(F.lds + r * KSTR + ch * 16) = v; }
        __syncthreads();
        attn_core<2>(F.lds + 32 * kh * KSTR, qf, o, m, l, fr, fq, true, 32 * kh, tok);
        __syncthreads();
    }
    LAS float* mg = (LAS float*)F.lds;
    if (kh == 1) {
#pragma unroll
        for (int c = 0; c < 16; ++c)
#pragma unroll
            for (int i = 0; i < 4; ++i) mg[(j * 66 + c * 4 + i) * 64 + F.lane] = o[c][i];
        mg[(j * 66 + 64) * 64 + F.lane] = m; mg[(j * 66 + 65) * 64 + F.lane] = l; }
    __syncthreads();
    if (kh == 0) { const float m2 = mg[(j * 66 + 64) * 64 + F.lane], l2 = mg[(j * 66 + 65) * 64 + F.lane]; const float mt = fmaxf(m, m2), a1 = ex2(m - mt), a2 = ex2(m2 - mt);
        float lt = l * a1 + l2 * a2; lt += __shfl_xor(lt, 16); lt += __shfl_xor(lt, 32);
        const size_t prow = ((size_t)b * 2 + sp) * 64 + 16 * j + fr; float* po = WSP(float, WS_PARTO) + prow * 256 + 4 * fq;
#pragma unroll
        for (int c = 0; c < 16; ++c) { f32x4 v;
#pragma unroll
            for (int i = 0; i < 4; ++i) v[i] = o[c][i] * a1 + mg[(j * 66 + c * 4 + i) * 64 + F.lane] * a2;
            *(f32x4*)(po + 16 * c) = v; }
        if (fq == 0) *(f32x2*)(WSP(float, WS_PARTML) + prow * 2) = (f32x2){mt, lt}; }
    __syncthreads();
}
__device__ __forceinline__ void attn_phase(Frame& F, const Args& A) {
    const int c = blockIdx.x;
    if (c & 1) for (int su = c; su < 256; su += F.G) attn_sample_unit(F, A, su >> 1, su & 1);
    for (int p = c; p < 512; p += F.G) { const int b = p >> 7, x = p & 127; attn_prompt_unit(F, b, x); attn_prompt_unit(F, b, 255 - x); }
    if (!(c & 1)) for (int su = c; su < 256; su += F.G) attn_sample_unit(F, A, su >> 1, su & 1);
}
__device__ __forceinline__ void attn_combine_phase(Frame& F) {
    const size_t gt = (size_t)blockIdx.x * NTHR + F.tid, NGT = (size_t)F.G * NTHR;
    const float* po = WSP(const float, WS_PARTO); const float* pml = WSP(const float, WS_PARTML); bf16* CTX = WSP(bf16, WS_CTX);
    for (size_t i = gt; i < (size_t)128 * 64 * 64; i += NGT) { const int b = (int)(i >> 12), r64 = (int)(i >> 6) & 63, d4 = (int)(i & 63) * 4;
        const size_t p0 = ((size_t)b * 2) * 64 + r64, p1 = p0 + 64; const f32x2 ml0 = *(const f32x2*)(pml + p0 * 2), ml1 = *(const f32x2*)(pml + p1 * 2);
        const float mt = fmaxf(ml0.x, ml1.x), a0 = ex2(ml0.x - mt), a1 = ex2(ml1.x - mt), inv = 1.0f / (ml0.y * a0 + ml1.y * a1);
        const f32x4 v = (*(const f32x4*)(po + p0 * 256 + d4) * a0 + *(const f32x4*)(po + p1 * 256 + d4) * a1) * inv;
        const int head = 2 * (r64 >> 4) + ((r64 & 15) >> 3), tok = r64 & 7;
        *(v2u*)(CTX + ((size_t)NP_ROWS + b * 8 + tok) * 2048 + head * 256 + d4) = (v2u){pk2(v[0], v[1]), pk2(v[2], v[3])}; }
}

__global__ void __launch_bounds__(NTHR, 2) mk_fwd(Args args) {
    extern __shared__ __attribute__((aligned(16))) unsigned char lds_raw[];
    Frame F;
    F.lds = (LAS unsigned char*)lds_raw;
    F.tid = threadIdx.x; F.lane = F.tid & 63; F.wave = __builtin_amdgcn_readfirstlane(F.tid >> 6); F.G = gridDim.x;
    const Args& A = args;
    F.out = args.out; F.ws = args.ws;
    volatile LAS unsigned* MISC = (volatile LAS unsigned*)(F.lds + MISC_OFF);
    for (int u = F.tid; u < (LDS_BYTES - RING_BYTES) / 4; u += NTHR) ((LAS unsigned*)(F.lds + RING_BYTES))[u] = 0u;
    __syncthreads();
    gu32* ctl = (gu32*)(F.ws + WS_CTL);
    XcdBarrier bar = xcd_barrier_post((unsigned*)(ctl + CW_BAR) + args.li * XCD_BAR_WORDS, MISC + 8);
    const int lo = args.ph_lo, hi = args.ph_hi;
#define IN(k) (lo <= (k) && (k) < hi)
#define SEAM(k) do { if (IN(k) && IN((k) + 1)) xcd_barrier(bar); } while (0)
    const float* MOD = WSP(const float, WS_MOD);
#define MODP(layer, chunk) (MOD + (size_t)(layer) * NCOND * 6144 + (chunk) * 1024)
#define GEMM(EpiT, E, Aptr, Bptr, Mv, Nv, Kv) do { pg8::Gemm g_{(const pg8::bf16_t*)(Aptr), (const pg8::bf16_t*)(Bptr), (Mv), (Nv), (Kv)}; pg8::StaticOrder S_; S_.init((Mv), (Nv), F.G, (int)blockIdx.x); \
        pg8::gemm_phase<EpiT, pg8::StaticOrder, true, true>(F.lds, g_, S_, E); } while (0)

    if (IN(0)) { p0_prologue(F, A); } SEAM(0);
    if (IN(1)) { pg8::EpiAda E{WSP(float, WS_MOD), A.in[9]}; GEMM(pg8::EpiAda, E, WSP(bf16, WS_AADA), WSP(bf16, WS_WADA), 256, 24576, 1024); } SEAM(1);
    if (IN(2)) { p2_first_h(F, A); } SEAM(2);

#define FFN_PHASES(L, B) \
    if (IN(B)) { pg8::EpiSwiglu E{WSP(pg8::bf16_t, WS_ACT)}; GEMM(pg8::EpiSwiglu, E, WSP(bf16, WS_HBUF), WSP(bf16, WS_WGU + (L) * SZ_WGU), M_ROWS, 2 * FF, 1024); } SEAM(B); \
    if (IN((B) + 1)) { pg8::EpiResid E{WSP(const float, WS_XRES), WSP(float, WS_PRE), MODP(L, 5), nullptr}; GEMM(pg8::EpiResid, E, WSP(bf16, WS_ACT), WSP(bf16, WS_WDN + (L) * SZ_WDN), M_ROWS, 1024, FF); } SEAM((B) + 1); \
    if (IN((B) + 2)) { ln_phase(F, A.in[12] + (L) * 1024, A.in[13] + (L) * 1024, (L) == 3 ? F.out + O_Y : WSP(float, WS_XRES), (L) == 3 ? nullptr : MODP((L) + 1, 0)); } SEAM((B) + 2);
#define MIXLN_PHASE(L, B) if (IN(B)) { ln_phase(F, A.in[10] + (L) * 1024, A.in[11] + (L) * 1024, WSP(float, WS_XRES), MODP(L, 3)); } SEAM(B);
#define GMLP_PHASES(L, J, B) \
    if (IN(B)) { pg8::EpiGmlpIn E{WSP(pg8::bf16_t, WS_U), WSP(pg8::bf16_t, WS_V), WSP(pg8::f32x2, WS_STATS)}; GEMM(pg8::EpiGmlpIn, E, WSP(bf16, WS_HBUF), WSP(bf16, WS_WIN + (J) * SZ_WIN), M_ROWS, 4096, 1024); } SEAM(B); \
    if (IN((B) + 1)) { spatial_phase(F, A, J); } SEAM((B) + 1); \
    if (IN((B) + 2)) { pg8::EpiResid E{WSP(const float, WS_XRES), WSP(float, WS_PRE), MODP(L, 2), nullptr}; GEMM(pg8::EpiResid, E, WSP(bf16, WS_U), WSP(bf16, WS_WOUT + (J) * SZ_WOUT), M_ROWS, 1024, 2048); } SEAM((B) + 2);

    GMLP_PHASES(0, 0, 3)
    MIXLN_PHASE(0, 6)
    FFN_PHASES(0, 7)
    if (IN(10)) { pg8::EpiGlu E{WSP(pg8::bf16_t, WS_GLU), A.in[24], F.out + O_CONV_P, F.out + O_CONV_S}; GEMM(pg8::EpiGlu, E, WSP(bf16, WS_HBUF), WSP(bf16, WS_WPW1), M_ROWS, 2048, 1024); } SEAM(10);
    if (IN(11)) { dwconv_phase(F, A); } SEAM(11);
    if (IN(12)) { pg8::EpiResid E{WSP(const float, WS_XRES), WSP(float, WS_PRE), MODP(1, 2), A.in[30]}; GEMM(pg8::EpiResid, E, WSP(bf16, WS_CONVO), WSP(bf16, WS_WPW2), M_ROWS, 1024, 1024); } SEAM(12);
    MIXLN_PHASE(1, 13)
    FFN_PHASES(1, 14)
    if (IN(17)) { pg8::EpiF32 E{WSP(float, WS_DPROJ), 768}; GEMM(pg8::EpiF32, E, WSP(bf16, WS_HBUF), WSP(bf16, WS_WDOWN), M_ROWS, 768, 1024); } SEAM(17);
    if (IN(18)) { mla_post_phase(F, A); } SEAM(18);
    if (IN(19)) { pg8::EpiQ E{WSP(pg8::bf16_t, WS_Q), QSCALE}; GEMM(pg8::EpiQ, E, WSP(bf16, WS_QLAT), WSP(bf16, WS_WQC), M_ROWS, 2560, 384); } SEAM(19);
    if (IN(20)) { attn_phase(F, A); } SEAM(20);
    if (IN(21)) { attn_combine_phase(F); } SEAM(21);
    if (IN(22)) { pg8::EpiResid E{WSP(const float, WS_XRES), WSP(float, WS_PRE), MODP(2, 2), nullptr}; GEMM(pg8::EpiResid, E, WSP(bf16, WS_CTX), WSP(bf16, WS_WVO), M_ROWS, 1024, 2048); } SEAM(22);
    MIXLN_PHASE(2, 23)
    FFN_PHASES(2, 24)
    GMLP_PHASES(3, 1, 27)
    MIXLN_PHASE(3, 30)
    FFN_PHASES(3, 31)
#undef IN
#undef SEAM
}

extern "C" void kernel_launch(void* const* d_in, const int* in_sizes, int n_in, void* d_out, int out_size, void* d_ws, size_t ws_size, hipStream_t stream) {
    static int grid = 0;
    if (grid == 0) {
        if (n_in != 38 || (size_t)out_size != O_END || ws_size < WS_END) { fprintf(stderr, "kernel_launch: unexpected shapes (n_in %d, out %d, ws %zu)\n", n_in, out_size, ws_size); grid = -1; return; }
        int dev = 0, cus = 0, per_cu = 0;
        if (hipGetDevice(&dev) != hipSuccess || hipDeviceGetAttribute(&cus, hipDeviceAttributeMultiprocessorCount, dev) != hipSuccess) { grid = -1; return; }
        if (hipFuncSetAttribute((const void*)mk_fwd, hipFuncAttributeMaxDynamicSharedMemorySize, LDS_BYTES) != hipSuccess) { fprintf(stderr, "kernel_launch: hipFuncSetAttribute failed\n"); grid = -1; return; }
        if (hipOccupancyMaxActiveBlocksPerMultiprocessor(&per_cu, (const void*)mk_fwd, NTHR, LDS_BYTES) != hipSuccess || per_cu < 1) fprintf(stderr, "kernel_launch: occupancy query reports %d\n", per_cu);
        (void)hipGetLastError();
        grid = cus;
    }
    if (grid < 0) return;
    if (hipMemsetAsync((char*)d_ws + WS_CTL, 0, CTL_ZERO_BYTES, stream) != hipSuccess) return;
    Args a{};
    for (int i = 0; i < 38; ++i) a.in[i] = (const float*)d_in[i];
    a.out = (float*)d_out; a.ws = (unsigned char*)d_ws;
    constexpr int NL = MK_N_LAUNCHES;
    for (int li = 0; li < NL; ++li) {
        a.ph_lo = (int)((long)NPH * li / NL); a.ph_hi = (int)((long)NPH * (li + 1) / NL); a.li = li; a.pad = 0;
        hipLaunchKernelGGL(mk_fwd, dim3(grid), dim3(NTHR), LDS_BYTES, stream, a);
    }
}
```

Measured before the change: 4.154 ms.

## Split-K the decode residual GEMMs, fold LN into residual, rebalance prologue work

Residual GEMMs now run the prompt rows through the regular tiled path. The 1024 decode rows instead go through a split-K pass that writes partial slabs, which the layer-norm phase reduces together with bias, gate and residual. Weight-transpose items are moved off the critical path into the adaLN GEMM phase, using blocks beyond the first 96. Several smaller changes come along: a Q-rope weight transpose, a precomputed WVO fusion, register-buffered transpose loads, and probe macros that can replay phases for timing. The goal is better load balance on the small decode GEMMs and overlap of prologue work, at the cost of extra slab traffic and a more complex LN phase.

```diff
diff --git a/kernel.hip b/kernel.hip
--- a/kernel.hip
+++ b/kernel.hip
@@ -2,6 +2,8 @@
 #include <cstdio>
 #include <cstdint>
 #include <cmath>
+#define PROBE_BUILD 0
+#define PROBE_CLS -1
 namespace pg8 {
 #define PG8_LAS __attribute__((address_space(3)))
 typedef unsigned short bf16_t;
@@ -14,8 +16,8 @@
 __host__ __device__ __forceinline__ void stage_rc(int b, int& R, int& C) { const int st = b / 1024, sb = b % 1024, swz = sb ^ (((sb >> 9) & 1) << 5); R = (st >> 1) * 16 + swz / 64; C = (st & 1) * 32 + (swz % 64) / 2; }
 __host__ __device__ __forceinline__ int perm32(int rho) { const int n = rho >> 4, i = rho & 15; return 8 * (i >> 2) + 4 * n + (i & 3); }
 
-struct Unit { int pm, pn; };
-struct Gemm { const bf16_t* A; const bf16_t* Bt; int M, N, K; };
+struct Unit { int pm, pn, kz; };
+struct Gemm { const bf16_t* A; const bf16_t* Bt; int M, N, K, lda, ldb; };
 
 struct StaticOrder {
     int nM, nN, nwg, G, c;
@@ -24,8 +26,15 @@
         const long L = (long)i * G + c; if (L >= nwg) return false;
         int wgid = (int)L; { const int q = nwg / NXCD, r = nwg % NXCD, xcd = wgid % NXCD, off = wgid / NXCD; wgid = (xcd < r ? xcd * (q + 1) : r * (q + 1) + (xcd - r) * q) + off; }
         const int nig = WGM * nN, gid = wgid / nig, fm = gid * WGM, gsz = (nM - fm) < WGM ? (nM - fm) : WGM;
-        u.pm = fm + ((wgid % nig) % gsz); u.pn = (wgid % nig) / gsz; return true;
-    }
+        u.pm = fm + ((wgid % nig) % gsz); u.pn = (wgid % nig) / gsz; u.kz = 0; return true;
+    }
+    __device__ __forceinline__ void a_ready(const Unit&) const {}
+    __device__ __forceinline__ void done(const Unit&) const {}
+};
+
+struct SplitOrder {
+    int pm0, nks, G, c;
+    __host__ __device__ bool next(int i, Unit& u) const { const int L = i * G + c; if (L >= 16 * nks) return false; u.kz = L >> 4; u.pm = pm0 + ((L & 15) >> 2); u.pn = L & 3; return true; }
     __device__ __forceinline__ void a_ready(const Unit&) const {}
     __device__ __forceinline__ void done(const Unit&) const {}
 };
@@ -91,7 +100,8 @@
                 for (int bj = 0; bj < 2; ++bj)
 #pragma unroll
                     for (int n = 0; n < 2; ++n) { const int o = bj * HALF + n * 16; const f32x4 xv = *(const f32x4*)(xp + o), gv = *(const f32x4*)(gp + o);
-                        *(f32x4*)(pp + o) = xv * DN_ALPHA + gv * (acc[ai][bj][m][n] + bv[bj][n]); } }
+                        *(f32x4*)(pp + o) = xv * DN_ALPHA + gv * (acc[ai][bj][m][n] + bv[bj][n]); }
+                asm volatile("" ::: "memory"); }
     }
 };
 struct EpiSwiglu {
@@ -181,6 +191,21 @@
                         *(f32x4*)(mod + ((size_t)l * NCOND + row) * 6144 + c) = acc[ai][bj][m][n] + *(const f32x4*)(bias + col); } } }
     }
 };
+struct EpiSlab {
+    static constexpr bool PERM = false, AFTER_DRAIN = false;
+    float* slab;
+    __device__ __forceinline__ void operator()(const f32x4 (&acc)[2][2][4][2], const Unit& u, int wr, int wc, int fr, int fq) const {
+        const int row0 = u.pm * BM + wr * 64 + fr - NP_ROWS, col0 = u.pn * BM + wc * 32 + 4 * fq; float* base = slab + (size_t)u.kz * NS_ROWS * DM;
+#pragma unroll
+        for (int ai = 0; ai < 2; ++ai)
+#pragma unroll
+            for (int m = 0; m < 4; ++m) { float* rowp = base + (size_t)(row0 + ai * HALF + m * 16) * DM + col0;
+#pragma unroll
+                for (int bj = 0; bj < 2; ++bj)
+#pragma unroll
+                    for (int n = 0; n < 2; ++n) *(f32x4*)(rowp + bj * HALF + n * 16) = acc[ai][bj][m][n]; }
+    }
+};
 template <class Epi, class Sched, bool ALIGN_EPI = false, bool SP2 = false>
 __device__ __forceinline__ void gemm_phase(PG8_LAS unsigned char* lds, const Gemm g, const Sched& S, const Epi& E) {
     const int tid = threadIdx.x, wid = __builtin_amdgcn_readfirstlane(tid >> 6), lane = tid & 63, wr = wid >> 2, wc = wid & 3, fr = lane & 15, fq = lane >> 4;
@@ -188,10 +213,10 @@
     unsigned voffA[2], voffB[2];
 #pragma unroll
     for (int i = 0; i < 2; ++i) { int R, C; stage_rc(tid * 16 + i * 8192, R, C); const int Rb = Epi::PERM ? ((R & ~31) + perm32(R & 31)) : R;
-        voffA[i] = (unsigned)(R * K + C) * 2u; voffB[i] = (unsigned)(Rb * K + C) * 2u; }
+        voffA[i] = (unsigned)(R * g.lda + C) * 2u; voffB[i] = (unsigned)(Rb * g.ldb + C) * 2u; }
     const size_t kstep = (size_t)(BK * 2);
-    const size_t hstep = (size_t)HALF * K * 2;
-    const size_t tstep = 2 * hstep;
+    const size_t hstepA = (size_t)HALF * g.lda * 2, hstepB = (size_t)HALF * g.ldb * 2;
+    const size_t tstepA = 2 * hstepA, tstepB = 2 * hstepB, zstep = (size_t)K * 2;
     const unsigned ldsw = (unsigned)wid * 1024u;
     const int aoff = lds_byte(wr * 64 + fr, fq * 8), boff = lds_byte(wc * 32 + fr, fq * 8);
 #define PG8_SA(b, h) (((b) * 2 + (h)) * HTB)
@@ -218,24 +243,24 @@
 #pragma unroll
                 for (int n = 0; n < 2; ++n) acc[a][b][m][n] = (f32x4){0.f, 0.f, 0.f, 0.f};
     bf16x8 At[4][2], B0[2][2], B1[2][2];
-    const char* cA = (const char*)g.A + (size_t)cur.pm * tstep; const char* cB = (const char*)g.Bt + (size_t)cur.pn * tstep;
+    const char* cA = (const char*)g.A + (size_t)cur.pm * tstepA + (size_t)cur.kz * zstep; const char* cB = (const char*)g.Bt + (size_t)cur.pn * tstepB + (size_t)cur.kz * zstep;
     S.a_ready(cur);
     if constexpr (SP2) {
-        PG8_STAGE(PG8_SB(0, 0), cB, voffB); PG8_STAGE(PG8_SB(0, 1), cB + hstep, voffB); PG8_STAGE(PG8_SA(0, 0), cA, voffA); PG8_STAGE(PG8_SA(0, 1), cA + hstep, voffA);
+        PG8_STAGE(PG8_SB(0, 0), cB, voffB); PG8_STAGE(PG8_SB(0, 1), cB + hstepB, voffB); PG8_STAGE(PG8_SA(0, 0), cA, voffA); PG8_STAGE(PG8_SA(0, 1), cA + hstepA, voffA);
         if (wr == 1) PG8_BAR;
         PG8_WAIT_V(2); PG8_BAR;
-        PG8_STAGE(PG8_SB(1, 0), cB + kstep, voffB); PG8_STAGE(PG8_SA(1, 0), cA + kstep, voffA); PG8_STAGE(PG8_SB(1, 1), cB + hstep + kstep, voffB);
+        PG8_STAGE(PG8_SB(1, 0), cB + kstep, voffB); PG8_STAGE(PG8_SA(1, 0), cA + kstep, voffA); PG8_STAGE(PG8_SB(1, 1), cB + hstepB + kstep, voffB);
         PG8_WAIT_V(6); PG8_BAR;
     } else {
-        PG8_STAGE(PG8_SB(0, 0), cB, voffB); PG8_STAGE(PG8_SA(0, 0), cA, voffA); PG8_STAGE(PG8_SB(0, 1), cB + hstep, voffB); PG8_STAGE(PG8_SA(0, 1), cA + hstep, voffA);
+        PG8_STAGE(PG8_SB(0, 0), cB, voffB); PG8_STAGE(PG8_SA(0, 0), cA, voffA); PG8_STAGE(PG8_SB(0, 1), cB + hstepB, voffB); PG8_STAGE(PG8_SA(0, 1), cA + hstepA, voffA);
         if (wr == 1) PG8_BAR;
         PG8_WAIT_V(4); PG8_BAR;
-        PG8_STAGE(PG8_SB(1, 0), cB + kstep, voffB); PG8_STAGE(PG8_SA(1, 0), cA + kstep, voffA); PG8_STAGE(PG8_SB(1, 1), cB + hstep + kstep, voffB);
+        PG8_STAGE(PG8_SB(1, 0), cB + kstep, voffB); PG8_STAGE(PG8_SA(1, 0), cA + kstep, voffA); PG8_STAGE(PG8_SB(1, 1), cB + hstepB + kstep, voffB);
         PG8_WAIT_V(6); PG8_BAR;
     }
     for (;;) {
         const bool has_next = S.next(ui + 1, nxt);
-        const char* nA = has_next ? (const char*)g.A + (size_t)nxt.pm * tstep : cA; const char* nB = has_next ? (const char*)g.Bt + (size_t)nxt.pn * tstep : cB;
+        const char* nA = has_next ? (const char*)g.A + (size_t)nxt.pm * tstepA + (size_t)nxt.kz * zstep : cA; const char* nB = has_next ? (const char*)g.Bt + (size_t)nxt.pn * tstepB + (size_t)nxt.kz * zstep : cB;
 #pragma unroll 1
         for (int t = 0; t < nt; t += 2) {
             const bool last = (t == nt - 2);
@@ -244,30 +269,30 @@
             const char* a3 = a2 + kstep; const char* b3 = b2 + kstep;
             if (last && has_next) S.a_ready(nxt);
             if constexpr (SP2) {
-            PG8_LDB(B0, 0, 0); PG8_LDB(B1, 0, 1); PG8_SCHED; PG8_LDA(At, 0, 0); PG8_STAGE(PG8_SA(1, 1), a1 + hstep, voffA);
+            PG8_LDB(B0, 0, 0); PG8_LDB(B1, 0, 1); PG8_SCHED; PG8_LDA(At, 0, 0); PG8_STAGE(PG8_SA(1, 1), a1 + hstepA, voffA);
             PG8_WAIT_V(8); PG8_WAIT_L(0); PG8_BAR; PG8_MMA(0, 0, At, B0); PG8_MMA(0, 1, At, B1); PG8_BAR; PG8_SCHED;
-            PG8_LDA(At, 0, 1); PG8_STAGE(PG8_SB(0, 0), b2, voffB); PG8_STAGE(PG8_SB(0, 1), b2 + hstep, voffB); PG8_STAGE(PG8_SA(0, 0), a2, voffA);
+            PG8_LDA(At, 0, 1); PG8_STAGE(PG8_SB(0, 0), b2, voffB); PG8_STAGE(PG8_SB(0, 1), b2 + hstepB, voffB); PG8_STAGE(PG8_SA(0, 0), a2, voffA);
             PG8_WAIT_V(8); PG8_WAIT_L(0); PG8_BAR; PG8_MMA(1, 0, At, B0); PG8_MMA(1, 1, At, B1); PG8_BAR; PG8_SCHED;
-            PG8_LDB(B0, 1, 0); PG8_LDB(B1, 1, 1); PG8_SCHED; PG8_LDA(At, 1, 0); PG8_STAGE(PG8_SA(0, 1), a2 + hstep, voffA);
+            PG8_LDB(B0, 1, 0); PG8_LDB(B1, 1, 1); PG8_SCHED; PG8_LDA(At, 1, 0); PG8_STAGE(PG8_SA(0, 1), a2 + hstepA, voffA);
             PG8_WAIT_V(8); PG8_WAIT_L(0); PG8_BAR; PG8_MMA(0, 0, At, B0); PG8_MMA(0, 1, At, B1); PG8_BAR; PG8_SCHED;
-            PG8_LDA(At, 1, 1); PG8_STAGE(PG8_SB(1, 0), b3, voffB); PG8_STAGE(PG8_SB(1, 1), b3 + hstep, voffB); PG8_STAGE(PG8_SA(1, 0), a3, voffA);
+            PG8_LDA(At, 1, 1); PG8_STAGE(PG8_SB(1, 0), b3, voffB); PG8_STAGE(PG8_SB(1, 1), b3 + hstepB, voffB); PG8_STAGE(PG8_SA(1, 0), a3, voffA);
             PG8_WAIT_V(8); PG8_WAIT_L(0); PG8_BAR; PG8_MMA(1, 0, At, B0); PG8_MMA(1, 1, At, B1); PG8_BAR; PG8_SCHED;
             } else {
-            PG8_LDB(B0, 0, 0); PG8_SCHED; PG8_LDA(At, 0, 0); PG8_STAGE(PG8_SA(1, 1), a1 + hstep, voffA);
+            PG8_LDB(B0, 0, 0); PG8_SCHED; PG8_LDA(At, 0, 0); PG8_STAGE(PG8_SA(1, 1), a1 + hstepA, voffA);
             PG8_WAIT_L(8); PG8_BAR; PG8_WAIT_L(0); PG8_MMA(0, 0, At, B0); PG8_BAR; PG8_SCHED;
             PG8_LDB(B1, 0, 1); PG8_STAGE(PG8_SB(0, 0), b2, voffB);
             PG8_BAR; PG8_WAIT_L(0); PG8_MMA(0, 1, At, B1); PG8_BAR;
             PG8_LDA(At, 0, 1); PG8_STAGE(PG8_SA(0, 0), a2, voffA);
             PG8_BAR; PG8_WAIT_L(0); PG8_MMA(1, 0, At, B0); PG8_BAR; PG8_SCHED;
-            PG8_STAGE(PG8_SB(0, 1), b2 + hstep, voffB);
+            PG8_STAGE(PG8_SB(0, 1), b2 + hstepB, voffB);
             PG8_WAIT_V(6); PG8_BAR; PG8_MMA(1, 1, At, B1); PG8_BAR;
-            PG8_LDB(B0, 1, 0); PG8_SCHED; PG8_LDA(At, 1, 0); PG8_STAGE(PG8_SA(0, 1), a2 + hstep, voffA);
+            PG8_LDB(B0, 1, 0); PG8_SCHED; PG8_LDA(At, 1, 0); PG8_STAGE(PG8_SA(0, 1), a2 + hstepA, voffA);
             PG8_WAIT_L(8); PG8_BAR; PG8_WAIT_L(0); PG8_MMA(0, 0, At, B0); PG8_BAR; PG8_SCHED;
             PG8_LDB(B1, 1, 1); PG8_STAGE(PG8_SB(1, 0), b3, voffB);
             PG8_BAR; PG8_WAIT_L(0); PG8_MMA(0, 1, At, B1); PG8_BAR;
             PG8_LDA(At, 1, 1); PG8_STAGE(PG8_SA(1, 0), a3, voffA);
             PG8_BAR; PG8_WAIT_L(0); PG8_MMA(1, 0, At, B0); PG8_BAR; PG8_SCHED;
-            PG8_STAGE(PG8_SB(1, 1), b3 + hstep, voffB);
+            PG8_STAGE(PG8_SB(1, 1), b3 + hstepB, voffB);
             PG8_WAIT_V(6); PG8_BAR; PG8_MMA(1, 1, At, B1); PG8_BAR;
             }
         }
@@ -306,6 +331,12 @@
 constexpr int NWAVES = 8, NTHR = 512;
 constexpr int FF = 2816, GD = 2048, NLAYER = 4;
 constexpr int NPH = 34;
+#ifndef PROBE_BUILD
+#define PROBE_BUILD 0
+#endif
+#ifndef PROBE_CLS
+#define PROBE_CLS -1
+#endif
 #ifndef MK_N_LAUNCHES
 #define MK_N_LAUNCHES 1
 #endif
@@ -347,7 +378,11 @@
 constexpr size_t WS_CTX   = WS_KC    + (size_t)M_ROWS * 320 * 2;
 constexpr size_t WS_PARTO = WS_CTX   + (size_t)M_ROWS * 2048 * 2;
 constexpr size_t WS_PARTML= WS_PARTO + (size_t)128 * 2 * 64 * 256 * 4;
-constexpr size_t WS_END   = WS_PARTML + (size_t)128 * 2 * 64 * 2 * 4;
+constexpr size_t WS_SLAB  = WS_PARTML + (size_t)128 * 2 * 64 * 2 * 4;
+constexpr size_t WS_UM    = WS_SLAB + (size_t)11 * 1024 * 1024 * 4;
+constexpr size_t WS_DUMX  = WS_UM + (size_t)M_ROWS * 2048 * 2;
+constexpr size_t WS_DUMH  = WS_DUMX + (size_t)M_ROWS * 1024 * 4;
+constexpr size_t WS_END   = WS_DUMH + (size_t)M_ROWS * 1024 * 2;
 constexpr int CW_TMO = 0, CW_BAR = 4096;
 
 constexpr size_t O_Y = 0, O_CKV_P = (size_t)M_ROWS * 1024, O_KR_P = O_CKV_P + (size_t)NP_ROWS * 256, O_CKV_S = O_KR_P + (size_t)NP_ROWS * 64, O_KR_S = O_CKV_S + (size_t)NS_ROWS * 256,
@@ -451,13 +486,17 @@
     int tid, lane, wave, G;
     float* out; unsigned char* ws;
 };
-struct Args { const float* in[38]; float* out; unsigned char* ws; int ph_lo, ph_hi, li, pad; };
-#define WSP(T, off) ((T*)(F.ws + (off)))
+struct Args { const float* in[38]; float* out; unsigned char* ws; int ph_lo, ph_hi, li, pad; int rep_s, rep_p; };
+__device__ __forceinline__ __attribute__((address_space(1))) unsigned char* ws_fresh(unsigned char* p) { unsigned long long a = (unsigned long long)p; asm volatile("" : "+s"(a)); return (__attribute__((address_space(1))) unsigned char*)a; }
+#define WSP(T, off) ((T*)(ws_fresh(F.ws) + (off)))
 
 __device__ __forceinline__ void tr_item(const float* W, int ldw, int coff, int K, int Ncols, bf16* WT, int mode, int hf, int roff, int item, int lane, LAS float* scr) {
     const int nblk = Ncols / 32, kb = item / nblk, nb = item % nblk, k0 = 64 * kb, n0 = 32 * nb;
-#pragma unroll 8
-    for (int i = 0; i < 32; ++i) { const int kk = 2 * i + (lane >> 5); scr[kk * 33 + (lane & 31)] = W[(size_t)(k0 + kk) * ldw + coff + n0 + (lane & 31)]; }
+    float tv[32];
+#pragma unroll
+    for (int i = 0; i < 32; ++i) { const int kk = 2 * i + (lane >> 5); tv[i] = W[(size_t)(k0 + kk) * ldw + coff + n0 + (lane & 31)]; }
+#pragma unroll
+    for (int i = 0; i < 32; ++i) { const int kk = 2 * i + (lane >> 5); scr[kk * 33 + (lane & 31)] = tv[i]; }
     asm volatile("s_waitcnt lgkmcnt(0)" ::: "memory");
     const int c = lane & 7;
 #pragma unroll
@@ -467,15 +506,24 @@
         *(v4u*)(WT + (size_t)drow * K + k0 + 8 * c) = o; }
     asm volatile("s_waitcnt lgkmcnt(0)" ::: "memory");
 }
-__device__ __forceinline__ void p0_prologue(Frame& F, const Args& A) {
+__device__ __forceinline__ void p0a_prologue(Frame& F, const Args& A) {
     LAS float* scr = (LAS float*)(F.lds + F.wave * 16384);
     const int gw = blockIdx.x * NWAVES + F.wave, NGW = F.G * NWAVES;
-    constexpr int I_ADA = 16 * 192, I_GU = 16 * 88, I_DN = 44 * 32, I_IN = 16 * 128, I_OUT = 32 * 32, I_PW1 = 16 * 32, I_PW2 = 16 * 32, I_DOWN = 16 * 22;
-    constexpr int NITEMS = 4 * I_ADA + 4 * (2 * I_GU + I_DN) + 2 * (I_IN + I_OUT) + 2 * I_PW1 + I_PW2 + I_DOWN;
+    constexpr int I_ADA = 16 * 192;
+    for (int it = gw; it < 4 * I_ADA; it += NGW) { const int l = it / I_ADA, r = it - l * I_ADA; tr_item(A.in[8] + (size_t)l * 1024 * 6144, 6144, 0, 1024, 6144, WSP(bf16, WS_WADA), 0, 0, l * 6144, r, F.lane, scr); }
+    const size_t gt = (size_t)blockIdx.x * NTHR + F.tid, NGT = (size_t)F.G * NTHR;
+    for (size_t i = gt; i < (size_t)256 * 1024 / 4; i += NGT) { const int r = (int)(i >> 8), c4 = (int)(i & 255) * 4; v2u o = (v2u){0u, 0u};
+        if (r < NCOND) { const f32x4 v = r < 4 ? *(const f32x4*)(A.in[6] + (size_t)r * 1024 + c4) : *(const f32x4*)(A.in[7] + (size_t)(r - 4) * 1024 + c4);
+            o.x = pk2(pg8::silu_f(v[0]), pg8::silu_f(v[1])); o.y = pk2(pg8::silu_f(v[2]), pg8::silu_f(v[3])); }
+        *(v2u*)(WSP(bf16, WS_AADA) + (size_t)r * 1024 + c4) = o; }
+}
+__device__ __forceinline__ void p0b_items(Frame& F, const Args& A, int slot, int nslots) {
+    LAS float* scr = (LAS float*)(F.lds + F.wave * 16384);
+    const int gw = slot * NWAVES + F.wave, NGW = nslots * NWAVES;
+    constexpr int I_GU = 16 * 88, I_DN = 44 * 32, I_IN = 16 * 128, I_OUT = 32 * 32, I_PW1 = 16 * 32, I_PW2 = 16 * 32, I_DOWN = 16 * 22, I_QR = 8 * 12;
+    constexpr int NITEMS = 4 * (2 * I_GU + I_DN) + 2 * (I_IN + I_OUT) + 2 * I_PW1 + I_PW2 + I_DOWN + I_QR;
     for (int it = gw; it < NITEMS; it += NGW) {
         int r = it; bool done = false;
-#pragma unroll
-        for (int l = 0; l < 4; ++l) { if (!done && r < I_ADA) { tr_item(A.in[8] + (size_t)l * 1024 * 6144, 6144, 0, 1024, 6144, WSP(bf16, WS_WADA), 0, 0, l * 6144, r, F.lane, scr); done = true; } r -= I_ADA; }
 #pragma unroll
         for (int l = 0; l < 4; ++l) {
             if (!done && r >= 0 && r < I_GU) { tr_item(A.in[14] + (size_t)l * 1024 * FF, FF, 0, 1024, FF, WSP(bf16, WS_WGU + l * SZ_WGU), 1, 0, 0, r, F.lane, scr); done = true; } r -= I_GU;
@@ -488,28 +536,46 @@
         if (!done && r >= 0 && r < I_PW1) { tr_item(A.in[23], 2048, 0, 1024, 1024, WSP(bf16, WS_WPW1), 1, 0, 0, r, F.lane, scr); done = true; } r -= I_PW1;
         if (!done && r >= 0 && r < I_PW1) { tr_item(A.in[23], 2048, 1024, 1024, 1024, WSP(bf16, WS_WPW1), 1, 1, 0, r, F.lane, scr); done = true; } r -= I_PW1;
         if (!done && r >= 0 && r < I_PW2) { tr_item(A.in[29], 1024, 0, 1024, 1024, WSP(bf16, WS_WPW2), 0, 0, 0, r, F.lane, scr); done = true; } r -= I_PW2;
-        if (!done && r >= 0 && r < I_DOWN) { tr_item(A.in[31], 704, 0, 1024, 704, WSP(bf16, WS_WDOWN), 0, 0, 0, r, F.lane, scr); done = true; }
-    }
-    const size_t gt = (size_t)blockIdx.x * NTHR + F.tid, NGT = (size_t)F.G * NTHR;
+        if (!done && r >= 0 && r < I_DOWN) { tr_item(A.in[31], 704, 0, 1024, 704, WSP(bf16, WS_WDOWN), 0, 0, 0, r, F.lane, scr); done = true; } r -= I_DOWN;
+        if (!done && r >= 0 && r < I_QR) { const int head = r / 12; tr_item(A.in[34], 1536, head * 192 + 128, 384, 64, WSP(bf16, WS_WQC), 0, 0, 2048 + head * 64, r - head * 12, F.lane, scr); done = true; }
+    }
+    for (int u = slot; u < 256; u += nslots) { const int h = u >> 5, dt = (u >> 1) & 15, chf = u & 1, d = dt * 64 + F.lane; float bcol[128];
+        const float* bp = A.in[37] + (size_t)h * 128 * 1024 + d;
+#pragma unroll
+        for (int v = 0; v < 128; ++v) bcol[v] = bp[(size_t)v * 1024];
+        unsigned ow[8];
+#pragma unroll 1
+        for (int i2 = 0; i2 < 8; ++i2) { float acc2[2];
+#pragma unroll
+            for (int ii = 0; ii < 2; ++ii) { const int c = chf * 128 + F.wave * 16 + 2 * i2 + ii; const float* ap = A.in[36] + ((size_t)c * 8 + h) * 128;
+                const int a0 = __float_as_int(ap[F.lane]), a1 = __float_as_int(ap[64 + F.lane]); float acc = 0.f;
+#pragma unroll
+                for (int v = 0; v < 64; ++v) acc += __int_as_float(__builtin_amdgcn_readlane(a0, v)) * bcol[v];
+#pragma unroll
+                for (int v = 0; v < 64; ++v) acc += __int_as_float(__builtin_amdgcn_readlane(a1, v)) * bcol[64 + v];
+                acc2[ii] = acc; }
+            const unsigned w = pk2(acc2[0], acc2[1]);
+#pragma unroll
+            for (int k = 0; k < 8; ++k) if (k == i2) ow[k] = w; }
+        bf16* op = WSP(bf16, WS_WVO) + (size_t)d * 2048 + h * 256 + chf * 128 + F.wave * 16;
+        *(v4u*)op = (v4u){ow[0], ow[1], ow[2], ow[3]}; *(v4u*)(op + 8) = (v4u){ow[4], ow[5], ow[6], ow[7]}; }
+    for (int u = slot; u < 192; u += nslots) { const int h = u / 24, rt = (u % 24) >> 2, cq = u & 3, r = rt * 64 + F.lane; float brow[128];
+        const f32x4* bp = (const f32x4*)(A.in[34] + (size_t)r * 1536 + h * 192);
+#pragma unroll
+        for (int k = 0; k < 32; ++k) { const f32x4 x = bp[k]; brow[4 * k] = x[0]; brow[4 * k + 1] = x[1]; brow[4 * k + 2] = x[2]; brow[4 * k + 3] = x[3]; }
+#pragma unroll 1
+        for (int i = 0; i < 8; ++i) { const int c = cq * 64 + F.wave * 8 + i; const float* ap = A.in[35] + ((size_t)c * 8 + h) * 128;
+            const int a0 = __float_as_int(ap[F.lane]), a1 = __float_as_int(ap[64 + F.lane]); float acc = 0.f;
+#pragma unroll
+            for (int n = 0; n < 64; ++n) acc += __int_as_float(__builtin_amdgcn_readlane(a0, n)) * brow[n];
+#pragma unroll
+            for (int n = 0; n < 64; ++n) acc += __int_as_float(__builtin_amdgcn_readlane(a1, n)) * brow[64 + n];
+            WSP(bf16, WS_WQC)[((size_t)h * 256 + c) * 384 + r] = (bf16)(pk2(acc, 0.f) & 0xffffu); } }
+    const size_t gt = (size_t)slot * NTHR + F.tid, NGT = (size_t)nslots * NTHR;
     for (size_t i = gt; i < (size_t)64 * 1024 / 8; i += NGT) *(v4u*)(WSP(bf16, WS_WDOWN) + (size_t)704 * 1024 + i * 8) = (v4u){0u, 0u, 0u, 0u};
-    for (size_t i = gt; i < (size_t)256 * 1024 / 4; i += NGT) { const int r = (int)(i >> 8), c4 = (int)(i & 255) * 4; v2u o = (v2u){0u, 0u};
-        if (r < NCOND) { const f32x4 v = r < 4 ? *(const f32x4*)(A.in[6] + (size_t)r * 1024 + c4) : *(const f32x4*)(A.in[7] + (size_t)(r - 4) * 1024 + c4);
-            o.x = pk2(pg8::silu_f(v[0]), pg8::silu_f(v[1])); o.y = pk2(pg8::silu_f(v[2]), pg8::silu_f(v[3])); }
-        *(v2u*)(WSP(bf16, WS_AADA) + (size_t)r * 1024 + c4) = o; }
     for (size_t i = gt; i < (size_t)4104 * 32; i += NGT) { const int pi = (int)(i >> 5), d = (int)(i & 31); const double pos = pi < 4096 ? (double)pi : (double)(8192 + pi - 4096);
         const double inv = exp2(-(double)d * (13.287712379549449 / 32.0)); const double ang = pos * inv; double sn, cs; sincos(ang, &sn, &cs);
         WSP(f32x2, WS_ROPE)[i] = (f32x2){(float)cs, (float)sn}; }
-    for (size_t i = gt; i < (size_t)2560 * 384; i += NGT) { const int n = (int)(i / 384), r = (int)(i % 384); float acc = 0.f;
-        if (n < 2048) { const int h = n >> 8, c = n & 255; const f32x4* a = (const f32x4*)(A.in[34] + (size_t)r * 1536 + h * 192); const f32x4* b = (const f32x4*)(A.in[35] + ((size_t)c * 8 + h) * 128);
-#pragma unroll 8
-            for (int k = 0; k < 32; ++k) { const f32x4 x = a[k], y = b[k]; acc += (x[0] * y[0] + x[1] * y[1]) + (x[2] * y[2] + x[3] * y[3]); } }
-        else { acc = A.in[34][(size_t)r * 1536 + ((n - 2048) >> 6) * 192 + 128 + ((n - 2048) & 63)]; }
-        WSP(bf16, WS_WQC)[i] = (bf16)(pk2(acc, 0.f) & 0xffffu); }
-    for (size_t i = gt; i < (size_t)2048 * 1024; i += NGT) { const int k = (int)(i >> 10), d = (int)(i & 1023), h = k >> 8, c = k & 255; float acc = 0.f;
-        const float* a = A.in[36] + ((size_t)c * 8 + h) * 128; const float* b = A.in[37] + (size_t)h * 128 * 1024 + d;
-#pragma unroll 8
-        for (int v = 0; v < 128; ++v) acc += a[v] * b[(size_t)v * 1024];
-        WSP(bf16, WS_WVO)[(size_t)d * 2048 + k] = (bf16)(pk2(acc, 0.f) & 0xffffu); }
     for (size_t i = gt; i < (size_t)128 * 22 * 256; i += NGT) { const int b = (int)(i / (22 * 256)), rem = (int)(i % (22 * 256));
         *(f32x4*)(F.out + O_CONV_S + (size_t)b * 30 * 1024 + (size_t)rem * 4) = *(const f32x4*)(A.in[4] + ((size_t)b * 30 + 8) * 1024 + (size_t)rem * 4); }
 }
@@ -521,31 +587,40 @@
     for (int row = gw; row < M_ROWS; row += NGW) { const float* xr = xrow_in(F, A, row); const float* mp = mod + (size_t)pg8::cond_of(row) * 6144;
 #pragma unroll
         for (int j = 0; j < 4; ++j) { const int c = 4 * F.lane + 256 * j; const f32x4 v = *(const f32x4*)(xr + c), sh = *(const f32x4*)(mp + c), sc = *(const f32x4*)(mp + 1024 + c);
-            *(f32x4*)(WSP(float, WS_XRES) + (size_t)row * 1024 + c) = v; const f32x4 h = v * (sc + 1.0f) + sh;
+            const f32x4 h = v * (sc + 1.0f) + sh;
             *(v2u*)(WSP(bf16, WS_HBUF) + (size_t)row * 1024 + c) = (v2u){pk2(h[0], h[1]), pk2(h[2], h[3])}; } }
 }
-__device__ __forceinline__ void ln_phase(Frame& F, const float* g, const float* b, float* xout, const float* modp) {
+__device__ __forceinline__ void ln_phase(Frame& F, const float* g, const float* b, float* xout, const float* modp, const float* gate, const float* bias, int nks, bf16* hout, const float* xres) {
     const int gw = blockIdx.x * NWAVES + F.wave, NGW = F.G * NWAVES;
-    const float* pre = WSP(const float, WS_PRE);
-    for (int row = gw; row < M_ROWS; row += NGW) { f32x4 v[4]; float s = 0.f;
-#pragma unroll
-        for (int j = 0; j < 4; ++j) { v[j] = *(const f32x4*)(pre + (size_t)row * 1024 + 4 * F.lane + 256 * j); s += (v[j][0] + v[j][1]) + (v[j][2] + v[j][3]); }
+    const float* pre = WSP(const float, WS_PRE); const float* slab = WSP(const float, WS_SLAB);
+    for (int row = gw; row < M_ROWS; row += NGW) { f32x4 v[4]; float s = 0.f; const int cond = pg8::cond_of(row);
+        if (row < NP_ROWS) {
+#pragma unroll
+            for (int j = 0; j < 4; ++j) v[j] = *(const f32x4*)(pre + (size_t)row * 1024 + 4 * F.lane + 256 * j);
+        } else {
+#pragma unroll
+            for (int j = 0; j < 4; ++j) { const int c = 4 * F.lane + 256 * j; f32x4 a = bias ? *(const f32x4*)(bias + c) : (f32x4){0.f, 0.f, 0.f, 0.f};
+                for (int k = 0; k < nks; ++k) a += *(const f32x4*)(slab + ((size_t)k * NS_ROWS + (row - NP_ROWS)) * 1024 + c);
+                v[j] = *(const f32x4*)(xres + (size_t)row * 1024 + c) * pg8::DN_ALPHA + *(const f32x4*)(gate + (size_t)cond * 6144 + c) * a; }
+        }
+#pragma unroll
+        for (int j = 0; j < 4; ++j) s += (v[j][0] + v[j][1]) + (v[j][2] + v[j][3]);
         const float mean = wave_sum(s) * (1.f / 1024.f); float s2 = 0.f;
 #pragma unroll
         for (int j = 0; j < 4; ++j) { v[j] = v[j] - mean; s2 += (v[j][0] * v[j][0] + v[j][1] * v[j][1]) + (v[j][2] * v[j][2] + v[j][3] * v[j][3]); }
         const float rstd = 1.0f / sqrtf(wave_sum(s2) * (1.f / 1024.f) + LN_EPS);
-        const float* mp = modp ? modp + (size_t)pg8::cond_of(row) * 6144 : nullptr;
+        const float* mp = modp ? modp + (size_t)cond * 6144 : nullptr;
 #pragma unroll
         for (int j = 0; j < 4; ++j) { const int c = 4 * F.lane + 256 * j; const f32x4 x = v[j] * rstd * *(const f32x4*)(g + c) + *(const f32x4*)(b + c);
             *(f32x4*)(xout + (size_t)row * 1024 + c) = x;
             if (mp) { const f32x4 h = x * (*(const f32x4*)(mp + 1024 + c) + 1.0f) + *(const f32x4*)(mp + c);
-                *(v2u*)(WSP(bf16, WS_HBUF) + (size_t)row * 1024 + c) = (v2u){pk2(h[0], h[1]), pk2(h[2], h[3])}; } } }
+                *(v2u*)(hout + (size_t)row * 1024 + c) = (v2u){pk2(h[0], h[1]), pk2(h[2], h[3])}; } } }
 }
 
 constexpr int VSTR = 544, WSTR = 272, SP_V = 0, SP_W = 128 * VSTR, SP_ST = SP_W + 128 * WSTR;
 __device__ __forceinline__ void spatial_phase(Frame& F, const Args& A, int j) {
     const float* lng = A.in[18] + (size_t)j * GD; const float* lnb = A.in[19] + (size_t)j * GD; const float* ws = A.in[20] + (size_t)j * 8 * 128 * 128; const float* bs = A.in[21] + (size_t)j * 8 * 128;
-    bf16* U = WSP(bf16, WS_U); const bf16* V = WSP(const bf16, WS_V); const f32x2* stats = WSP(const f32x2, WS_STATS);
+    const bf16* U = WSP(const bf16, WS_U); bf16* UM = WSP(bf16, WS_UM); const bf16* V = WSP(const bf16, WS_V); const f32x2* stats = WSP(const f32x2, WS_STATS);
     float* gv_out = F.out + O_GV + (size_t)j * 1024 * 2048;
     const int fr = F.lane & 15, fq = F.lane >> 4;
     LAS f32x2* rst = (LAS f32x2*)(F.lds + SP_ST);
@@ -587,45 +662,83 @@
                 acc[0] = mfma16(af[0][ks], bfr, acc[0]); acc[1] = mfma16(af[1][ks], bfr, acc[1]); }
             const int t = 16 * tt + fr; const float bias = bs[g * 128 + (smp ? (t & 7) : t)];
 #pragma unroll
-            for (int ct = 0; ct < 2; ++ct) { bf16* up = U + (size_t)(row0 + t) * 2048 + g * 256 + 32 * F.wave + 16 * ct + 4 * fq; const v2u uu = *(const v2u*)up;
-                *(v2u*)up = (v2u){pk2(bflo(uu.x) * (acc[ct][0] + bias), bfhi(uu.x) * (acc[ct][1] + bias)), pk2(bflo(uu.y) * (acc[ct][2] + bias), bfhi(uu.y) * (acc[ct][3] + bias))}; } }
+            for (int ct = 0; ct < 2; ++ct) { const size_t uo = (size_t)(row0 + t) * 2048 + g * 256 + 32 * F.wave + 16 * ct + 4 * fq; const v2u uu = *(const v2u*)(U + uo);
+                *(v2u*)(UM + uo) = (v2u){pk2(bflo(uu.x) * (acc[ct][0] + bias), bfhi(uu.x) * (acc[ct][1] + bias)), pk2(bflo(uu.y) * (acc[ct][2] + bias), bfhi(uu.y) * (acc[ct][3] + bias))}; } }
         __syncthreads();
     }
 }
 
+constexpr int DW_X = 0, DW_RED = 62 * 2048;
 __device__ __forceinline__ void dwconv_phase(Frame& F, const Args& A) {
-    const int gw = blockIdx.x * NWAVES + F.wave, NGW = F.G * NWAVES;
     const bf16* glu = WSP(const bf16, WS_GLU); bf16* co = WSP(bf16, WS_CONVO);
     const float* wdw = A.in[25]; const float* bdw = A.in[26]; const float* lg = A.in[27]; const float* lb = A.in[28]; const float* stc = A.in[4];
-    const int c0 = 16 * F.lane;
-    for (int row = gw; row < M_ROWS; row += NGW) { float y[16];
-#pragma unroll
-        for (int e = 0; e < 16; e += 4) { const f32x4 bb = *(const f32x4*)(bdw + c0 + e); y[e] = bb[0]; y[e + 1] = bb[1]; y[e + 2] = bb[2]; y[e + 3] = bb[3]; }
-        const bool smp = row >= NP_ROWS; const int t = smp ? ((row - NP_ROWS) & 7) : (row & 4095); const int sb = smp ? ((row - NP_ROWS) >> 3) : 0;
-        for (int k = 0; k < 31; ++k) { float x[16]; bool have = true;
-            if (!smp) { const int tp = t - 30 + k; if (tp < 0) have = false; else { const v4u a = *(const v4u*)(glu + (size_t)(row - 30 + k) * 1024 + c0), b = *(const v4u*)(glu + (size_t)(row - 30 + k) * 1024 + c0 + 8);
-                    x[0] = bflo(a.x); x[1] = bfhi(a.x); x[2] = bflo(a.y); x[3] = bfhi(a.y); x[4] = bflo(a.z); x[5] = bfhi(a.z); x[6] = bflo(a.w); x[7] = bfhi(a.w);
-                    x[8] = bflo(b.x); x[9] = bfhi(b.x); x[10] = bflo(b.y); x[11] = bfhi(b.y); x[12] = bflo(b.z); x[13] = bfhi(b.z); x[14] = bflo(b.w); x[15] = bfhi(b.w); } }
-            else { const int idx = t + k; if (idx < 30) { const float* sp = stc + ((size_t)sb * 30 + idx) * 1024 + c0;
+    {
+        const int c2 = 2 * F.tid; float w0[31], w1[31];
+#pragma unroll
+        for (int k = 0; k < 31; ++k) { const f32x2 w = *(const f32x2*)(wdw + (size_t)k * 1024 + c2); w0[k] = w.x; w1[k] = w.y; }
+        const f32x2 bb = *(const f32x2*)(bdw + c2), gg = *(const f32x2*)(lg + c2), be = *(const f32x2*)(lb + c2);
+        LAS float* red = (LAS float*)(F.lds + DW_RED);
+        for (int u = blockIdx.x; u < NP_ROWS / 32; u += F.G) { const int row0 = u * 32, t0 = row0 & 4095;
+            for (int cid = F.tid; cid < 62 * 128; cid += NTHR) { const int r = cid >> 7, ch = cid & 127; v4u v = (v4u){0u, 0u, 0u, 0u};
+                if (t0 - 30 + r >= 0) v = *(const v4u*)(glu + (size_t)(row0 - 30 + r) * 1024 + ch * 8);
+                *(LAS v4u*)(F.lds + DW_X + r * 2048 + ch * 16) = v; }
+            __syncthreads();
+#pragma unroll 1
+            for (int g = 0; g < 8; ++g) {
+                float a0[4] = {bb.x, bb.x, bb.x, bb.x}, a1[4] = {bb.y, bb.y, bb.y, bb.y};
+#pragma unroll
+                for (int j = 0; j < 34; ++j) { const unsigned xv = *(const LAS unsigned*)(F.lds + DW_X + (4 * g + j) * 2048 + F.tid * 4); const float x0 = bflo(xv), x1 = bfhi(xv);
+#pragma unroll
+                    for (int i = 0; i < 4; ++i) { const int k = j - i; if (k >= 0 && k < 31) { a0[i] += w0[k] * x0; a1[i] += w1[k] * x1; } } }
+                float rs[8];
+#pragma unroll
+                for (int i = 0; i < 4; ++i) { rs[i] = a0[i] + a1[i]; rs[4 + i] = a0[i] * a0[i] + a1[i] * a1[i]; }
+#pragma unroll
+                for (int i = 0; i < 8; ++i) rs[i] = wave_sum(rs[i]);
+                LAS float* rp = red + (g & 1) * 64;
+                if (F.lane == 0) {
+#pragma unroll
+                    for (int i = 0; i < 8; ++i) rp[F.wave * 8 + i] = rs[i]; }
+                __syncthreads();
+#pragma unroll
+                for (int i = 0; i < 4; ++i) { float s = 0.f, ss = 0.f;
+#pragma unroll
+                    for (int wv = 0; wv < 8; ++wv) { s += rp[wv * 8 + i]; ss += rp[wv * 8 + 4 + i]; }
+                    const float mean = s * (1.f / 1024.f), rstd = 1.0f / sqrtf(fmaxf(ss * (1.f / 1024.f) - mean * mean, 0.f) + LN_EPS);
+                    const float y0 = pg8::silu_f((a0[i] - mean) * rstd * gg.x + be.x), y1 = pg8::silu_f((a1[i] - mean) * rstd * gg.y + be.y);
+                    *(unsigned*)(co + (size_t)(row0 + 4 * g + i) * 1024 + c2) = pk2(y0, y1); }
+            }
+            __syncthreads();
+        }
+    }
+    {
+        const int gw = blockIdx.x * NWAVES + F.wave, NGW = F.G * NWAVES; const int c0 = 16 * F.lane;
+        for (int row = NP_ROWS + gw; row < M_ROWS; row += NGW) { float y[16];
+#pragma unroll
+            for (int e = 0; e < 16; e += 4) { const f32x4 bb = *(const f32x4*)(bdw + c0 + e); y[e] = bb[0]; y[e + 1] = bb[1]; y[e + 2] = bb[2]; y[e + 3] = bb[3]; }
+            const int t = (row - NP_ROWS) & 7, sb = (row - NP_ROWS) >> 3;
+#pragma unroll 4
+            for (int k = 0; k < 31; ++k) { float x[16]; const int idx = t + k;
+                if (idx < 30) { const float* sp = stc + ((size_t)sb * 30 + idx) * 1024 + c0;
 #pragma unroll
                     for (int e = 0; e < 16; e += 4) { const f32x4 q = *(const f32x4*)(sp + e); x[e] = q[0]; x[e + 1] = q[1]; x[e + 2] = q[2]; x[e + 3] = q[3]; } }
                 else { const size_t gr = (size_t)NP_ROWS + sb * 8 + (idx - 30); const v4u a = *(const v4u*)(glu + gr * 1024 + c0), b = *(const v4u*)(glu + gr * 1024 + c0 + 8);
                     x[0] = bflo(a.x); x[1] = bfhi(a.x); x[2] = bflo(a.y); x[3] = bfhi(a.y); x[4] = bflo(a.z); x[5] = bfhi(a.z); x[6] = bflo(a.w); x[7] = bfhi(a.w);
-                    x[8] = bflo(b.x); x[9] = bfhi(b.x); x[10] = bflo(b.y); x[11] = bfhi(b.y); x[12] = bflo(b.z); x[13] = bfhi(b.z); x[14] = bflo(b.w); x[15] = bfhi(b.w); } }
-            if (have) {
-#pragma unroll
-                for (int e = 0; e < 16; e += 4) { const f32x4 w = *(const f32x4*)(wdw + (size_t)k * 1024 + c0 + e); y[e] += w[0] * x[e]; y[e + 1] += w[1] * x[e + 1]; y[e + 2] += w[2] * x[e + 2]; y[e + 3] += w[3] * x[e + 3]; } } }
-        float s = 0.f;
-#pragma unroll
-        for (int e = 0; e < 16; ++e) s += y[e];
-        const float mean = wave_sum(s) * (1.f / 1024.f); float s2 = 0.f;
-#pragma unroll
-        for (int e = 0; e < 16; ++e) { y[e] -= mean; s2 += y[e] * y[e]; }
-        const float rstd = 1.0f / sqrtf(wave_sum(s2) * (1.f / 1024.f) + LN_EPS);
-        unsigned o[8];
-#pragma unroll
-        for (int e = 0; e < 16; e += 2) { const float a = pg8::silu_f(y[e] * rstd * lg[c0 + e] + lb[c0 + e]), b = pg8::silu_f(y[e + 1] * rstd * lg[c0 + e + 1] + lb[c0 + e + 1]); o[e >> 1] = pk2(a, b); }
-        *(v4u*)(co + (size_t)row * 1024 + c0) = (v4u){o[0], o[1], o[2], o[3]}; *(v4u*)(co + (size_t)row * 1024 + c0 + 8) = (v4u){o[4], o[5], o[6], o[7]}; }
+                    x[8] = bflo(b.x); x[9] = bfhi(b.x); x[10] = bflo(b.y); x[11] = bfhi(b.y); x[12] = bflo(b.z); x[13] = bfhi(b.z); x[14] = bflo(b.w); x[15] = bfhi(b.w); }
+#pragma unroll
+                for (int e = 0; e < 16; e += 4) { const f32x4 w = *(const f32x4*)(wdw + (size_t)k * 1024 + c0 + e); y[e] += w[0] * x[e]; y[e + 1] += w[1] * x[e + 1]; y[e + 2] += w[2] * x[e + 2]; y[e + 3] += w[3] * x[e + 3]; } }
+            float s = 0.f;
+#pragma unroll
+            for (int e = 0; e < 16; ++e) s += y[e];
+            const float mean = wave_sum(s) * (1.f / 1024.f); float s2 = 0.f;
+#pragma unroll
+            for (int e = 0; e < 16; ++e) { y[e] -= mean; s2 += y[e] * y[e]; }
+            const float rstd = 1.0f / sqrtf(wave_sum(s2) * (1.f / 1024.f) + LN_EPS);
+            unsigned o[8];
+#pragma unroll
+            for (int e = 0; e < 16; e += 2) { const float a = pg8::silu_f(y[e] * rstd * lg[c0 + e] + lb[c0 + e]), b = pg8::silu_f(y[e + 1] * rstd * lg[c0 + e + 1] + lb[c0 + e + 1]); o[e >> 1] = pk2(a, b); }
+            *(v4u*)(co + (size_t)row * 1024 + c0) = (v4u){o[0], o[1], o[2], o[3]}; *(v4u*)(co + (size_t)row * 1024 + c0 + 8) = (v4u){o[4], o[5], o[6], o[7]}; }
+    }
 }
 
 __device__ __forceinline__ void mla_post_phase(Frame& F, const Args& A) {
@@ -651,17 +764,28 @@
             kc[(size_t)row * 320 + 256 + F.lane] = (bf16)(pk2(o1, 0.f) & 0xffffu); kc[(size_t)row * 320 + 288 + F.lane] = (bf16)(pk2(o2, 0.f) & 0xffffu); } }
 }
 
-constexpr int KSTR = 656, KIMG = 64 * KSTR;
+constexpr int KSTR = 672, KIMG = 64 * KSTR;
 template <int NKT>
 __device__ __forceinline__ void attn_core(const LAS unsigned char* imgw, const bf16x8 (&qf)[10], f32x4 (&o)[16], float& m, float& l, int fr, int fq, bool domask, int key0, int limit) {
     f32x4 s[NKT];
-#pragma unroll
-    for (int kt = 0; kt < NKT; ++kt) { s[kt] = (f32x4){0.f, 0.f, 0.f, 0.f}; bf16x8 kf[10];
-#pragma unroll
-        for (int ks = 0; ks < 10; ++ks) kf[ks] = *(const LAS bf16x8*)(imgw + (16 * kt + fr) * KSTR + ks * 64 + fq * 16);
-#pragma unroll
-        for (int ks = 0; ks < 10; ++ks) s[kt] = mfma16(kf[ks], qf[ks], s[kt]);
-        __builtin_amdgcn_sched_barrier(0); }
+    const LAS unsigned char* kb = imgw + fr * KSTR + fq * 16;
+    bf16x8 kf[2][5];
+#define KLOAD(buf, b) do { _Pragma("unroll") for (int i_ = 0; i_ < 5; ++i_) kf[buf][i_] = *(const LAS bf16x8*)(kb + (16 * ((b) >> 1)) * KSTR + (5 * ((b) & 1) + i_) * 64); } while (0)
+    KLOAD(0, 0);
+#pragma unroll
+    for (int b = 0; b < 2 * NKT; ++b) {
+        if (b + 1 < 2 * NKT) KLOAD((b + 1) & 1, b + 1);
+        __builtin_amdgcn_sched_barrier(0);
+        if ((b & 1) == 0) s[b >> 1] = (f32x4){0.f, 0.f, 0.f, 0.f};
+#pragma unroll
+        for (int i = 0; i < 5; ++i) s[b >> 1] = mfma16(kf[b & 1][i], qf[5 * (b & 1) + i], s[b >> 1]);
+        __builtin_amdgcn_sched_barrier(0);
+    }
+#undef KLOAD
+    const LAS unsigned char* vb = imgw + (4 * fq + (fr >> 2)) * KSTR + 8 * (fr & 3);
+    v4i16 vlo[2][4], vhi[2][4];
+#define VLOAD(buf, g) do { _Pragma("unroll") for (int c_ = 0; c_ < 4; ++c_) { vlo[buf][c_] = lds_tr(vb + (32 * ((g) >> 2)) * KSTR + (4 * ((g) & 3) + c_) * 32); vhi[buf][c_] = lds_tr(vb + (32 * ((g) >> 2) + 16) * KSTR + (4 * ((g) & 3) + c_) * 32); } } while (0)
+    VLOAD(0, 0);
     if (domask) {
 #pragma unroll
         for (int kt = 0; kt < NKT; ++kt)
@@ -677,21 +801,27 @@
 #pragma unroll
     for (int kt = 0; kt < NKT; ++kt)
 #pragma unroll
-        for (int i = 0; i < 4; ++i) { const float p = s[kt][i] <= -1e29f ? 0.f : ex2(s[kt][i] - mn); s[kt][i] = p; ps += p; }
+        for (int i = 0; i < 4; ++i) { const float p = ex2(s[kt][i] - mn); s[kt][i] = p; ps += p; }
     l = l * alpha + ps;
-#pragma unroll
-    for (int c = 0; c < 16; ++c) o[c] = o[c] * alpha;
+    if (__any(alpha != 1.0f)) {
+#pragma unroll
+        for (int c = 0; c < 16; ++c) o[c] = o[c] * alpha; }
+    bf16x8 pf[NKT / 2];
 #pragma unroll
     for (int k2 = 0; k2 < NKT / 2; ++k2) { v4u pw; pw.x = pk2(s[2 * k2][0], s[2 * k2][1]); pw.y = pk2(s[2 * k2][2], s[2 * k2][3]); pw.z = pk2(s[2 * k2 + 1][0], s[2 * k2 + 1][1]); pw.w = pk2(s[2 * k2 + 1][2], s[2 * k2 + 1][3]);
-        const bf16x8 pf = __builtin_bit_cast(bf16x8, pw);
-        const LAS unsigned char* vb = imgw + (32 * k2 + 4 * fq + (fr >> 2)) * KSTR + 8 * (fr & 3);
-#pragma unroll
-        for (int c4 = 0; c4 < 16; c4 += 4) { v4i16 lo[4], hi[4];
-#pragma unroll
-            for (int c = 0; c < 4; ++c) { lo[c] = lds_tr(vb + (c4 + c) * 32); hi[c] = lds_tr(vb + 16 * KSTR + (c4 + c) * 32); }
-#pragma unroll
-            for (int c = 0; c < 4; ++c) o[c4 + c] = mfma16((bf16x8){lo[c][0], lo[c][1], lo[c][2], lo[c][3], hi[c][0], hi[c][1], hi[c][2], hi[c][3]}, pf, o[c4 + c]);
-            __builtin_amdgcn_sched_barrier(0); } }
+        pf[k2] = __builtin_bit_cast(bf16x8, pw); }
+    __builtin_amdgcn_sched_barrier(0);
+    constexpr int NG = (NKT / 2) * 4;
+#pragma unroll
+    for (int g = 0; g < NG; ++g) {
+        if (g + 1 < NG) VLOAD((g + 1) & 1, g + 1);
+        __builtin_amdgcn_sched_barrier(0);
+#pragma unroll
+        for (int c = 0; c < 4; ++c) { const int cc = 4 * (g & 3) + c;
+            o[cc] = mfma16((bf16x8){vlo[g & 1][c][0], vlo[g & 1][c][1], vlo[g & 1][c][2], vlo[g & 1][c][3], vhi[g & 1][c][0], vhi[g & 1][c][1], vhi[g & 1][c][2], vhi[g & 1][c][3]}, pf[g >> 2], o[cc]); }
+        __builtin_amdgcn_sched_barrier(0);
+    }
+#undef VLOAD
 }
 __device__ __forceinline__ void load_qfrags(bf16x8 (&qf)[10], const bf16* qrow, int head, int fq, const f32x2* ropetab, int posidx) {
 #pragma unroll
@@ -712,9 +842,12 @@
 #pragma unroll
     for (int c = 0; c < 16; ++c) o[c] = (f32x4){0.f, 0.f, 0.f, 0.f};
     float m = -1e30f, l = 0.f;
-    v4u st[5];
-#define PLOAD(T) do { _Pragma("unroll") for (int i = 0; i < 5; ++i) { const int cid = F.tid + 512 * i, r = cid / 40, ch = cid % 40; st[i] = *(const v4u*)(KC + (rowbase + 64 * (T) + r) * 320 + ch * 8); } } while (0)
-#define PSTORE(buf) do { _Pragma("unroll") for (int i = 0; i < 5; ++i) { const int cid = F.tid + 512 * i, r = cid / 40, ch = cid % 40; *(LAS v4u*)(F.lds + (buf) * KIMG + r * KSTR + ch * 16) = st[i]; } } while (0)
+    v4u st[5]; unsigned loff[5];
+#pragma unroll
+    for (int i = 0; i < 5; ++i) { const int cid = F.tid + 512 * i; loff[i] = (unsigned)((cid / 40) * KSTR + (cid % 40) * 16); }
+    const unsigned goff = (unsigned)F.tid * 16u;
+#define PLOAD(T) do { const char* tb_ = (const char*)(KC + (rowbase + 64 * (T)) * 320); _Pragma("unroll") for (int i = 0; i < 5; ++i) st[i] = *(const v4u*)(tb_ + i * 8192 + goff); } while (0)
+#define PSTORE(buf) do { _Pragma("unroll") for (int i = 0; i < 5; ++i) *(LAS v4u*)(F.lds + (buf) * KIMG + loff[i]) = st[i]; } while (0)
     PLOAD(0); PSTORE(0); __syncthreads();
     for (int T = 0; T < NT; ++T) {
         if (T + 1 < NT) PLOAD(T + 1);
@@ -739,12 +872,12 @@
     for (int c = 0; c < 16; ++c) o[c] = (f32x4){0.f, 0.f, 0.f, 0.f};
     float m = -1e30f, l = 0.f;
     f32x4 sc[8], sk[2];
-#define SLOAD(T) do { const size_t kr0 = (size_t)ptab[(T) >> 1] * 128 + ((T) & 1) * 64; \
-        _Pragma("unroll") for (int i = 0; i < 8; ++i) { const int cid = F.tid + 512 * i; sc[i] = __builtin_nontemporal_load((const f32x4*)(cckv + (kr0 + (cid >> 6)) * 256 + (cid & 63) * 4)); } \
-        _Pragma("unroll") for (int i = 0; i < 2; ++i) { const int cid = F.tid + 512 * i; sk[i] = __builtin_nontemporal_load((const f32x4*)(ckr + (kr0 + (cid >> 4)) * 64 + (cid & 15) * 4)); } } while (0)
-#define SSTORE(buf) do { \
-        _Pragma("unroll") for (int i = 0; i < 8; ++i) { const int cid = F.tid + 512 * i; *(LAS v2u*)(F.lds + (buf) * KIMG + (cid >> 6) * KSTR + (cid & 63) * 8) = (v2u){pk2(sc[i][0], sc[i][1]), pk2(sc[i][2], sc[i][3])}; } \
-        _Pragma("unroll") for (int i = 0; i < 2; ++i) { const int cid = F.tid + 512 * i; *(LAS v2u*)(F.lds + (buf) * KIMG + (cid >> 4) * KSTR + 512 + (cid & 15) * 8) = (v2u){pk2(sk[i][0], sk[i][1]), pk2(sk[i][2], sk[i][3])}; } } while (0)
+#define SLOAD(T) do { const size_t kr0 = (size_t)ptab[(T) >> 1] * 128 + ((T) & 1) * 64; int t_ = F.tid; asm volatile("" : "+v"(t_)); \
+        _Pragma("unroll") for (int i = 0; i < 8; ++i) { const int cid = t_ + 512 * i; sc[i] = __builtin_nontemporal_load((const f32x4*)(cckv + (kr0 + (cid >> 6)) * 256 + (cid & 63) * 4)); } \
+        _Pragma("unroll") for (int i = 0; i < 2; ++i) { const int cid = t_ + 512 * i; sk[i] = __builtin_nontemporal_load((const f32x4*)(ckr + (kr0 + (cid >> 4)) * 64 + (cid & 15) * 4)); } } while (0)
+#define SSTORE(buf) do { int t_ = F.tid; asm volatile("" : "+v"(t_)); \
+        _Pragma("unroll") for (int i = 0; i < 8; ++i) { const int cid = t_ + 512 * i; *(LAS v2u*)(F.lds + (buf) * KIMG + (cid >> 6) * KSTR + (cid & 63) * 8) = (v2u){pk2(sc[i][0], sc[i][1]), pk2(sc[i][2], sc[i][3])}; } \
+        _Pragma("unroll") for (int i = 0; i < 2; ++i) { const int cid = t_ + 512 * i; *(LAS v2u*)(F.lds + (buf) * KIMG + (cid >> 4) * KSTR + 512 + (cid & 15) * 8) = (v2u){pk2(sk[i][0], sk[i][1]), pk2(sk[i][2], sk[i][3])}; } } while (0)
     SLOAD(0); SSTORE(0); __syncthreads();
     for (int T = 0; T < 64; ++T) {
         if (T + 1 < 64) SLOAD(T + 1);
@@ -784,9 +917,10 @@
 }
 __device__ __forceinline__ void attn_phase(Frame& F, const Args& A) {
     const int c = blockIdx.x;
-    if (c & 1) for (int su = c; su < 256; su += F.G) attn_sample_unit(F, A, su >> 1, su & 1);
-    for (int p = c; p < 512; p += F.G) { const int b = p >> 7, x = p & 127; attn_prompt_unit(F, b, x); attn_prompt_unit(F, b, 255 - x); }
-    if (!(c & 1)) for (int su = c; su < 256; su += F.G) attn_sample_unit(F, A, su >> 1, su & 1);
+    const int rs = A.rep_s, rp = A.rep_p;
+    if (c & 1) for (int r_ = 0; r_ < rs; ++r_) for (int su = c; su < 256; su += F.G) attn_sample_unit(F, A, su >> 1, su & 1);
+    for (int r_ = 0; r_ < rp; ++r_) for (int p = c; p < 512; p += F.G) { const int b = p >> 7, x = p & 127; attn_prompt_unit(F, b, x); attn_prompt_unit(F, b, 255 - x); }
+    if (!(c & 1)) for (int r_ = 0; r_ < rs; ++r_) for (int su = c; su < 256; su += F.G) attn_sample_unit(F, A, su >> 1, su & 1);
 }
 __device__ __forceinline__ void attn_combine_phase(Frame& F) {
     const size_t gt = (size_t)blockIdx.x * NTHR + F.tid, NGT = (size_t)F.G * NTHR;
@@ -813,44 +947,51 @@
     XcdBarrier bar = xcd_barrier_post((unsigned*)(ctl + CW_BAR) + args.li * XCD_BAR_WORDS, MISC + 8);
     const int lo = args.ph_lo, hi = args.ph_hi;
 #define IN(k) (lo <= (k) && (k) < hi)
+#define REP(cls, ...) do { __VA_ARGS__; if (PROBE_CLS == (cls)) { __syncthreads(); __VA_ARGS__; } } while (0)
 #define SEAM(k) do { if (IN(k) && IN((k) + 1)) xcd_barrier(bar); } while (0)
     const float* MOD = WSP(const float, WS_MOD);
 #define MODP(layer, chunk) (MOD + (size_t)(layer) * NCOND * 6144 + (chunk) * 1024)
-#define GEMM(EpiT, E, Aptr, Bptr, Mv, Nv, Kv) do { pg8::Gemm g_{(const pg8::bf16_t*)(Aptr), (const pg8::bf16_t*)(Bptr), (Mv), (Nv), (Kv)}; pg8::StaticOrder S_; S_.init((Mv), (Nv), F.G, (int)blockIdx.x); \
+#define GEMM(EpiT, E, Aptr, Bptr, Mv, Nv, Kv) do { pg8::Gemm g_{(const pg8::bf16_t*)(Aptr), (const pg8::bf16_t*)(Bptr), (Mv), (Nv), (Kv), (Kv), (Kv)}; pg8::StaticOrder S_; S_.init((Mv), (Nv), F.G, (int)blockIdx.x); \
         pg8::gemm_phase<EpiT, pg8::StaticOrder, true, true>(F.lds, g_, S_, E); } while (0)
-
-    if (IN(0)) { p0_prologue(F, A); } SEAM(0);
-    if (IN(1)) { pg8::EpiAda E{WSP(float, WS_MOD), A.in[9]}; GEMM(pg8::EpiAda, E, WSP(bf16, WS_AADA), WSP(bf16, WS_WADA), 256, 24576, 1024); } SEAM(1);
-    if (IN(2)) { p2_first_h(F, A); } SEAM(2);
+#define GEMM_RESID(LAYER, CHUNK, BIAS, Aptr, Bptr, Kv) do { pg8::EpiResid E_{((LAYER) == 0 && (CHUNK) == 2) ? A.in[0] : WSP(const float, WS_XRES), WSP(float, WS_PRE), MODP(LAYER, CHUNK), (BIAS)}; GEMM(pg8::EpiResid, E_, Aptr, Bptr, NP_ROWS, 1024, Kv); \
+        pg8::Gemm g2_{(const pg8::bf16_t*)(Aptr), (const pg8::bf16_t*)(Bptr), M_ROWS, 1024, 256, (Kv), (Kv)}; pg8::SplitOrder S2_{NP_ROWS / 256, (Kv) / 256, F.G, (int)blockIdx.x}; pg8::EpiSlab E2_{WSP(float, WS_SLAB)}; \
+        pg8::gemm_phase<pg8::EpiSlab, pg8::SplitOrder, true, true>(F.lds, g2_, S2_, E2_); } while (0)
+
+    if (IN(0)) { REP(0, p0a_prologue(F, A)); } SEAM(0);
+    if (IN(1)) { pg8::EpiAda E{WSP(float, WS_MOD), A.in[9]};
+        REP(1, GEMM(pg8::EpiAda, E, WSP(bf16, WS_AADA), WSP(bf16, WS_WADA), 256, 24576, 1024); __syncthreads();
+               if (F.G > 96) { if ((int)blockIdx.x >= 96) { p0b_items(F, A, 2 * ((int)blockIdx.x - 96), 2 * F.G - 96); p0b_items(F, A, 2 * ((int)blockIdx.x - 96) + 1, 2 * F.G - 96); } else p0b_items(F, A, 2 * (F.G - 96) + (int)blockIdx.x, 2 * F.G - 96); }
+               else p0b_items(F, A, (int)blockIdx.x, F.G)); } SEAM(1);
+    if (IN(2)) { REP(2, p2_first_h(F, A)); } SEAM(2);
 
 #define FFN_PHASES(L, B) \
-    if (IN(B)) { pg8::EpiSwiglu E{WSP(pg8::bf16_t, WS_ACT)}; GEMM(pg8::EpiSwiglu, E, WSP(bf16, WS_HBUF), WSP(bf16, WS_WGU + (L) * SZ_WGU), M_ROWS, 2 * FF, 1024); } SEAM(B); \
-    if (IN((B) + 1)) { pg8::EpiResid E{WSP(const float, WS_XRES), WSP(float, WS_PRE), MODP(L, 5), nullptr}; GEMM(pg8::EpiResid, E, WSP(bf16, WS_ACT), WSP(bf16, WS_WDN + (L) * SZ_WDN), M_ROWS, 1024, FF); } SEAM((B) + 1); \
-    if (IN((B) + 2)) { ln_phase(F, A.in[12] + (L) * 1024, A.in[13] + (L) * 1024, (L) == 3 ? F.out + O_Y : WSP(float, WS_XRES), (L) == 3 ? nullptr : MODP((L) + 1, 0)); } SEAM((B) + 2);
-#define MIXLN_PHASE(L, B) if (IN(B)) { ln_phase(F, A.in[10] + (L) * 1024, A.in[11] + (L) * 1024, WSP(float, WS_XRES), MODP(L, 3)); } SEAM(B);
+    if (IN(B)) { pg8::EpiSwiglu E{WSP(pg8::bf16_t, WS_ACT)}; REP(3, GEMM(pg8::EpiSwiglu, E, WSP(bf16, WS_HBUF), WSP(bf16, WS_WGU + (L) * SZ_WGU), M_ROWS, 2 * FF, 1024)); } SEAM(B); \
+    if (IN((B) + 1)) { REP(4, GEMM_RESID(L, 5, nullptr, WSP(bf16, WS_ACT), WSP(bf16, WS_WDN + (L) * SZ_WDN), FF)); } SEAM((B) + 1); \
+    if (IN((B) + 2)) { if (PROBE_CLS == 5) ln_phase(F, A.in[12] + (L) * 1024, A.in[13] + (L) * 1024, WSP(float, WS_DUMX), (L) == 3 ? nullptr : MODP((L) + 1, 0), MODP(L, 5), nullptr, FF / 256, WSP(bf16, WS_DUMH), WSP(const float, WS_XRES)); ln_phase(F, A.in[12] + (L) * 1024, A.in[13] + (L) * 1024, (L) == 3 ? F.out + O_Y : WSP(float, WS_XRES), (L) == 3 ? nullptr : MODP((L) + 1, 0), MODP(L, 5), nullptr, FF / 256, WSP(bf16, WS_HBUF), WSP(const float, WS_XRES)); } SEAM((B) + 2);
+#define MIXLN_PHASE(L, B, BIAS, NKS) if (IN(B)) { if (PROBE_CLS == 5) ln_phase(F, A.in[10] + (L) * 1024, A.in[11] + (L) * 1024, WSP(float, WS_DUMX), MODP(L, 3), MODP(L, 2), (BIAS), (NKS), WSP(bf16, WS_DUMH), (L) == 0 ? A.in[1] - (size_t)NP_ROWS * 1024 : WSP(const float, WS_XRES)); ln_phase(F, A.in[10] + (L) * 1024, A.in[11] + (L) * 1024, WSP(float, WS_XRES), MODP(L, 3), MODP(L, 2), (BIAS), (NKS), WSP(bf16, WS_HBUF), (L) == 0 ? A.in[1] - (size_t)NP_ROWS * 1024 : WSP(const float, WS_XRES)); } SEAM(B);
 #define GMLP_PHASES(L, J, B) \
-    if (IN(B)) { pg8::EpiGmlpIn E{WSP(pg8::bf16_t, WS_U), WSP(pg8::bf16_t, WS_V), WSP(pg8::f32x2, WS_STATS)}; GEMM(pg8::EpiGmlpIn, E, WSP(bf16, WS_HBUF), WSP(bf16, WS_WIN + (J) * SZ_WIN), M_ROWS, 4096, 1024); } SEAM(B); \
-    if (IN((B) + 1)) { spatial_phase(F, A, J); } SEAM((B) + 1); \
-    if (IN((B) + 2)) { pg8::EpiResid E{WSP(const float, WS_XRES), WSP(float, WS_PRE), MODP(L, 2), nullptr}; GEMM(pg8::EpiResid, E, WSP(bf16, WS_U), WSP(bf16, WS_WOUT + (J) * SZ_WOUT), M_ROWS, 1024, 2048); } SEAM((B) + 2);
+    if (IN(B)) { pg8::EpiGmlpIn E{WSP(pg8::bf16_t, WS_U), WSP(pg8::bf16_t, WS_V), WSP(pg8::f32x2, WS_STATS)}; REP(6, GEMM(pg8::EpiGmlpIn, E, WSP(bf16, WS_HBUF), WSP(bf16, WS_WIN + (J) * SZ_WIN), M_ROWS, 4096, 1024)); } SEAM(B); \
+    if (IN((B) + 1)) { REP(8, spatial_phase(F, A, J)); } SEAM((B) + 1); \
+    if (IN((B) + 2)) { REP(7, GEMM_RESID(L, 2, nullptr, WSP(bf16, WS_UM), WSP(bf16, WS_WOUT + (J) * SZ_WOUT), 2048)); } SEAM((B) + 2);
 
     GMLP_PHASES(0, 0, 3)
-    MIXLN_PHASE(0, 6)
+    MIXLN_PHASE(0, 6, nullptr, 8)
     FFN_PHASES(0, 7)
-    if (IN(10)) { pg8::EpiGlu E{WSP(pg8::bf16_t, WS_GLU), A.in[24], F.out + O_CONV_P, F.out + O_CONV_S}; GEMM(pg8::EpiGlu, E, WSP(bf16, WS_HBUF), WSP(bf16, WS_WPW1), M_ROWS, 2048, 1024); } SEAM(10);
-    if (IN(11)) { dwconv_phase(F, A); } SEAM(11);
-    if (IN(12)) { pg8::EpiResid E{WSP(const float, WS_XRES), WSP(float, WS_PRE), MODP(1, 2), A.in[30]}; GEMM(pg8::EpiResid, E, WSP(bf16, WS_CONVO), WSP(bf16, WS_WPW2), M_ROWS, 1024, 1024); } SEAM(12);
-    MIXLN_PHASE(1, 13)
+    if (IN(10)) { pg8::EpiGlu E{WSP(pg8::bf16_t, WS_GLU), A.in[24], F.out + O_CONV_P, F.out + O_CONV_S}; REP(9, GEMM(pg8::EpiGlu, E, WSP(bf16, WS_HBUF), WSP(bf16, WS_WPW1), M_ROWS, 2048, 1024)); } SEAM(10);
+    if (IN(11)) { REP(10, dwconv_phase(F, A)); } SEAM(11);
+    if (IN(12)) { REP(11, GEMM_RESID(1, 2, A.in[30], WSP(bf16, WS_CONVO), WSP(bf16, WS_WPW2), 1024)); } SEAM(12);
+    MIXLN_PHASE(1, 13, A.in[30], 4)
     FFN_PHASES(1, 14)
-    if (IN(17)) { pg8::EpiF32 E{WSP(float, WS_DPROJ), 768}; GEMM(pg8::EpiF32, E, WSP(bf16, WS_HBUF), WSP(bf16, WS_WDOWN), M_ROWS, 768, 1024); } SEAM(17);
-    if (IN(18)) { mla_post_phase(F, A); } SEAM(18);
-    if (IN(19)) { pg8::EpiQ E{WSP(pg8::bf16_t, WS_Q), QSCALE}; GEMM(pg8::EpiQ, E, WSP(bf16, WS_QLAT), WSP(bf16, WS_WQC), M_ROWS, 2560, 384); } SEAM(19);
+    if (IN(17)) { pg8::EpiF32 E{WSP(float, WS_DPROJ), 768}; REP(12, GEMM(pg8::EpiF32, E, WSP(bf16, WS_HBUF), WSP(bf16, WS_WDOWN), M_ROWS, 768, 1024)); } SEAM(17);
+    if (IN(18)) { REP(13, mla_post_phase(F, A)); } SEAM(18);
+    if (IN(19)) { pg8::EpiQ E{WSP(pg8::bf16_t, WS_Q), QSCALE}; REP(14, GEMM(pg8::EpiQ, E, WSP(bf16, WS_QLAT), WSP(bf16, WS_WQC), M_ROWS, 2560, 384)); } SEAM(19);
     if (IN(20)) { attn_phase(F, A); } SEAM(20);
-    if (IN(21)) { attn_combine_phase(F); } SEAM(21);
-    if (IN(22)) { pg8::EpiResid E{WSP(const float, WS_XRES), WSP(float, WS_PRE), MODP(2, 2), nullptr}; GEMM(pg8::EpiResid, E, WSP(bf16, WS_CTX), WSP(bf16, WS_WVO), M_ROWS, 1024, 2048); } SEAM(22);
-    MIXLN_PHASE(2, 23)
+    if (IN(21)) { REP(17, attn_combine_phase(F)); } SEAM(21);
+    if (IN(22)) { REP(18, GEMM_RESID(2, 2, nullptr, WSP(bf16, WS_CTX), WSP(bf16, WS_WVO), 2048)); } SEAM(22);
+    MIXLN_PHASE(2, 23, nullptr, 8)
     FFN_PHASES(2, 24)
     GMLP_PHASES(3, 1, 27)
-    MIXLN_PHASE(3, 30)
+    MIXLN_PHASE(3, 30, nullptr, 8)
     FFN_PHASES(3, 31)
 #undef IN
 #undef SEAM
@@ -872,6 +1013,7 @@
     Args a{};
     for (int i = 0; i < 38; ++i) a.in[i] = (const float*)d_in[i];
     a.out = (float*)d_out; a.ws = (unsigned char*)d_ws;
+    a.rep_s = PROBE_CLS == 15 ? 2 : 1; a.rep_p = PROBE_CLS == 16 ? 2 : 1;
     constexpr int NL = MK_N_LAUNCHES;
     for (int li = 0; li < NL; ++li) {
         a.ph_lo = (int)((long)NPH * li / NL); a.ph_hi = (int)((long)NPH * (li + 1) / NL); a.li = li; a.pad = 0;
```

Result: faster. 3.559 ms (-14.3%).
